# Performance work log

Measured on AMD Instinct MI355X. Metric: run time of the kernel, lower is better.

The kernel has to match this reference:

```python
"""Two consecutive layers of a conditioned hybrid autoregressive decoder trunk.

Inputs:
  x          (BATCH, SEQ, D_MODEL) float32  residual stream
  c          (BATCH, D_MODEL)      float32  per-sequence conditioning vector
  positions  (BATCH, SEQ)          int32    absolute token positions (rotary)
  plus all learned parameters (see setup_inputs).
Output:
  (BATCH, SEQ, D_MODEL) residual stream after DEPTH layers.

Every layer is a macaron triple of sub-layers: half-step SwiGLU FFN, token mixer,
half-step SwiGLU FFN. Each sub-layer is sandwich-normalised (RMSNorm before and
after) and adaLN-modulated by c (shift/scale on the pre-norm output, gate on the
post-norm output that is added to the residual).
Even layers: one combined input projection feeding parallel head groups of a
Mamba-2 SSD mixer and a LongNet-style dilated sliding-window attention; the two
outputs are concatenated into one output projection.
Odd layers: chunked gMLP spatial-gating unit with per-group causal 128x128
position-mixing matrices.
"""
import math
import jax, jax.numpy as jnp
from jax import lax
import numpy as np

D_MODEL = 2048
BATCH = 8
SEQ = 2048
DEPTH = 2

N_SUBLAYERS = 3
FFN_DIM = 5632
FFN_RES_WEIGHT = 0.5
MIXER_RES_WEIGHT = 1.0
NORM_EPS = 1e-6

SSD_HEADS = 32
SSD_HEAD_DIM = 64
SSD_WIDTH = SSD_HEADS * SSD_HEAD_DIM
SSD_GROUPS = 4
SSD_STATE = 128
SSD_CONV = 4
SSD_CHUNK = 128
SSD_BC_WIDTH = SSD_GROUPS * SSD_STATE
SSD_CONV_CH = SSD_WIDTH + 2 * SSD_BC_WIDTH

ATT_HEADS = 16
ATT_HEAD_DIM = 128
ATT_WIDTH = ATT_HEADS * ATT_HEAD_DIM
DILATED_PATTERNS = ((128, 1), (512, 4), (2048, 16))
ATT_BLOCK = 128
ROPE_THETA = 10000.0

HYB_SPLIT_SIZES = (SSD_WIDTH, SSD_CONV_CH, SSD_HEADS, ATT_WIDTH, ATT_WIDTH, ATT_WIDTH)
HYB_IN_WIDTH = SSD_WIDTH + SSD_CONV_CH + SSD_HEADS + 3 * ATT_WIDTH
HYB_OUT_WIDTH = SSD_WIDTH + ATT_WIDTH

SGU_WIDTH = 4096
SGU_GROUPS = 8
SGU_CHUNK = 128

N_HYB_LAYERS = (DEPTH + 1) // 2
N_SGU_LAYERS = DEPTH // 2


def rms_norm(x, g):
    x32 = x.astype(jnp.float32)
    y = x32 * lax.rsqrt(jnp.mean(x32 * x32, axis=-1, keepdims=True) + NORM_EPS)
    return (y * g.astype(jnp.float32)).astype(x.dtype)


def layer_norm(x, g, b):
    x32 = x.astype(jnp.float32)
    mu = jnp.mean(x32, axis=-1, keepdims=True)
    var = jnp.mean(jnp.square(x32 - mu), axis=-1, keepdims=True)
    y = (x32 - mu) * lax.rsqrt(var + NORM_EPS)
    return (y * g.astype(jnp.float32) + b.astype(jnp.float32)).astype(x.dtype)


def swiglu_ffn(h, w_gate, w_up, w_down):
    return (jax.nn.silu(h @ w_gate) * (h @ w_up)) @ w_down


def modulated_sublayer(x, mod, g_pre, g_post, res_weight, fn):
    shift, scale, gate = mod[:, 0, None, :], mod[:, 1, None, :], mod[:, 2, None, :]
    h = rms_norm(x, g_pre) * (1 + scale) + shift
    return x + res_weight * (1 + gate) * rms_norm(fn(h), g_post)


def apply_rope(t, positions):
    half = t.shape[-1] // 2
    inv_freq = ROPE_THETA ** (-jnp.arange(half, dtype=jnp.float32) / half)
    ang = positions.astype(jnp.float32)[..., None] * inv_freq
    cos = jnp.cos(ang)[:, :, None, :]
    sin = jnp.sin(ang)[:, :, None, :]
    t32 = t.astype(jnp.float32)
    t1, t2 = t32[..., :half], t32[..., half:]
    return jnp.concatenate([t1 * cos - t2 * sin, t2 * cos + t1 * sin], axis=-1).astype(t.dtype)


def causal_depthwise_conv(x, w, b):
    k = w.shape[0]
    out = lax.conv_general_dilated(
        x, w[:, None, :], window_strides=(1,), padding=((k - 1, 0),),
        dimension_numbers=("NWC", "WIO", "NWC"), feature_group_count=x.shape[-1])
    return out + b


def ssd_chunked_scan(x, dt, a, bmat, cmat):
    """Mamba-2 state-space duality, chunked form.
    x (B,S,H,P), dt (B,S,H), a (H,), bmat/cmat (B,S,G,N); all float32.
    Returns y (B,S,H,P)."""
    b, s, h, p = x.shape
    g, n = bmat.shape[2], bmat.shape[3]
    k = h // g
    cl = min(SSD_CHUNK, s)
    nc = s // cl
    xc = (x * dt[..., None]).reshape(b, nc, cl, g, k, p)
    adt = (a * dt).reshape(b, nc, cl, g, k).transpose(0, 3, 4, 1, 2)
    bc = bmat.reshape(b, nc, cl, g, n)
    cc = cmat.reshape(b, nc, cl, g, n)
    acs = jnp.cumsum(adt, axis=-1)
    causal = jnp.tril(jnp.ones((cl, cl), dtype=bool))
    seg = acs[..., :, None] - acs[..., None, :]
    decay = jnp.exp(jnp.where(causal, seg, -jnp.inf))
    cb = jnp.einsum("bclgn,bcsgn->bcgls", cc, bc)
    y_diag = jnp.einsum("bcgls,bgkcls,bcsgkp->bclgkp", cb, decay, xc)
    state_decay = jnp.exp(acs[..., -1:] - acs)
    states = jnp.einsum("bclgn,bgkcl,bclgkp->bcgkpn", bc, state_decay, xc)
    chunk_decay = jnp.exp(acs[..., -1])

    def step(carry, inp):
        st, dec = inp
        return carry * dec[..., None, None] + st, carry

    h0 = jnp.zeros((b, g, k, p, n), dtype=jnp.float32)
    _, prev = lax.scan(step, h0, (states.transpose(1, 0, 2, 3, 4, 5), chunk_decay.transpose(3, 0, 1, 2)))
    prev = prev.transpose(1, 0, 2, 3, 4, 5)
    y_off = jnp.einsum("bclgn,bcgkpn,bgkcl->bclgkp", cc, prev, jnp.exp(acs))
    return (y_diag + y_off).reshape(b, s, h, p)


def dilated_window_attention(q, k, v, window, dilation):
    """Causal dilated sliding window: query t attends to t, t-d, t-2d, ..., t-window.
    Keys are gathered by stride: positions are split into `dilation` residue classes,
    each a contiguous subsequence on which the pattern is a 129-key causal band,
    evaluated over 128-query blocks against (previous, current) key blocks.
    q,k,v: (B,S,H,dh). Returns normalised output (B,S,H,dh) f32 and log-denominator (B,S,H)."""
    b, s, h, dh = q.shape
    sub_len = s // dilation
    span = window // dilation
    blk = min(ATT_BLOCK, sub_len)
    nb = sub_len // blk

    def to_blocks(t):
        t = t.reshape(b, sub_len, dilation, h, dh).transpose(0, 2, 3, 1, 4)
        return t.reshape(b, dilation, h, nb, blk, dh)

    def with_prev(t):
        tp = jnp.concatenate([jnp.zeros_like(t[:, :, :, :1]), t], axis=3)
        return jnp.concatenate([tp[:, :, :, :-1], tp[:, :, :, 1:]], axis=4)

    qb = to_blocks(q)
    kw = with_prev(to_blocks(k))
    vw = with_prev(to_blocks(v))
    scores = jnp.einsum("brhnqd,brhnkd->brhnqk", qb, kw,
                        preferred_element_type=jnp.float32) * (dh ** -0.5)
    q_idx = jnp.arange(blk)[:, None] + blk
    k_idx = jnp.arange(2 * blk)[None, :]
    dist = q_idx - k_idx
    k_pos = jnp.arange(nb)[:, None, None] * blk - blk + k_idx[None]
    mask = (dist >= 0)[None] & (dist <= span)[None] & (k_pos >= 0)
    scores = jnp.where(mask, scores, -jnp.inf)
    lse = jax.nn.logsumexp(scores, axis=-1)
    probs = jnp.exp(scores - lse[..., None])
    out = jnp.einsum("brhnqk,brhnkd->brhnqd", probs, vw.astype(jnp.float32))
    out = out.reshape(b, dilation, h, sub_len, dh).transpose(0, 3, 1, 2, 4).reshape(b, s, h, dh)
    lse = lse.reshape(b, dilation, h, sub_len).transpose(0, 3, 1, 2).reshape(b, s, h)
    return out, lse


def hybrid_ssd_attention(h, positions, w_in, conv_w, conv_b, dt_bias, a_log, d_skip, ssd_norm_g, w_out):
    b, s, _ = h.shape
    proj = h @ w_in
    split_at = [int(i) for i in np.cumsum(HYB_SPLIT_SIZES)[:-1]]
    z, xbc, dt_raw, q, k, v = jnp.split(proj, split_at, axis=-1)
    xbc = jax.nn.silu(causal_depthwise_conv(xbc, conv_w, conv_b)).astype(jnp.float32)
    xs = xbc[..., :SSD_WIDTH].reshape(b, s, SSD_HEADS, SSD_HEAD_DIM)
    bm = xbc[..., SSD_WIDTH:SSD_WIDTH + SSD_BC_WIDTH].reshape(b, s, SSD_GROUPS, SSD_STATE)
    cm = xbc[..., SSD_WIDTH + SSD_BC_WIDTH:].reshape(b, s, SSD_GROUPS, SSD_STATE)
    dt = jax.nn.softplus(dt_raw.astype(jnp.float32) + dt_bias.astype(jnp.float32))
    a = -jnp.exp(a_log.astype(jnp.float32))
    y = ssd_chunked_scan(xs, dt, a, bm, cm) + xs * d_skip.astype(jnp.float32)[:, None]
    y = y.reshape(b, s, SSD_WIDTH) * jax.nn.silu(z.astype(jnp.float32))
    y_a = rms_norm(y, ssd_norm_g).astype(h.dtype)
    q = apply_rope(q.reshape(b, s, ATT_HEADS, ATT_HEAD_DIM), positions)
    k = apply_rope(k.reshape(b, s, ATT_HEADS, ATT_HEAD_DIM), positions)
    v = v.reshape(b, s, ATT_HEADS, ATT_HEAD_DIM)
    outs, lses = [], []
    for window, dilation in DILATED_PATTERNS:
        o, l = dilated_window_attention(q, k, v, window, dilation)
        outs.append(o)
        lses.append(l)
    weights = jax.nn.softmax(jnp.stack(lses, axis=0), axis=0)
    y_b = jnp.sum(weights[..., None] * jnp.stack(outs, axis=0), axis=0)
    y_b = y_b.reshape(b, s, ATT_WIDTH).astype(h.dtype)
    return jnp.concatenate([y_a, y_b], axis=-1) @ w_out


def chunked_sgu_mixer(h, w_in, b_in, ln_g, ln_b, w_spatial, b_spatial, w_out):
    b, s, _ = h.shape
    zz = jax.nn.gelu(h @ w_in + b_in)
    u, v = zz[..., :SGU_WIDTH], zz[..., SGU_WIDTH:]
    v = layer_norm(v, ln_g, ln_b)
    nc = s // SGU_CHUNK
    vc = v.reshape(b, nc, SGU_CHUNK, SGU_GROUPS, SGU_WIDTH // SGU_GROUPS)
    causal = jnp.tril(jnp.ones((SGU_CHUNK, SGU_CHUNK), dtype=bool))
    ws = jnp.where(causal, w_spatial, 0)
    mixed = jnp.einsum("gts,bcsgd->bctgd", ws, vc) + b_spatial.T[None, None, :, :, None]
    return (u * mixed.reshape(b, s, SGU_WIDTH)) @ w_out


def setup_inputs(seed: int = 0) -> dict:
    key = jax.random.key(seed)
    ks = iter(jax.random.split(key, 32))
    f32 = jnp.float32
    nrm = lambda shape, scale: jax.random.normal(next(ks), shape, f32) * scale
    x = nrm((BATCH, SEQ, D_MODEL), 1.0)
    c = nrm((BATCH, D_MODEL), 1.0)
    offsets = jax.random.randint(next(ks), (BATCH, 1), 0, 4096, dtype=jnp.int32)
    positions = offsets + jnp.arange(SEQ, dtype=jnp.int32)[None, :]
    w_mod = nrm((DEPTH, D_MODEL, N_SUBLAYERS * 3 * D_MODEL), 0.1 * D_MODEL ** -0.5)
    b_mod = nrm((DEPTH, N_SUBLAYERS * 3 * D_MODEL), 0.02)
    norm_pre = 1.0 + nrm((DEPTH, N_SUBLAYERS, D_MODEL), 0.02)
    norm_post = 1.0 + nrm((DEPTH, N_SUBLAYERS, D_MODEL), 0.02)
    ffn_w_gate = nrm((DEPTH, 2, D_MODEL, FFN_DIM), D_MODEL ** -0.5)
    ffn_w_up = nrm((DEPTH, 2, D_MODEL, FFN_DIM), D_MODEL ** -0.5)
    ffn_w_down = nrm((DEPTH, 2, FFN_DIM, D_MODEL), FFN_DIM ** -0.5)
    hyb_w_in = nrm((N_HYB_LAYERS, D_MODEL, HYB_IN_WIDTH), D_MODEL ** -0.5)
    hyb_conv_w = nrm((N_HYB_LAYERS, SSD_CONV, SSD_CONV_CH), SSD_CONV ** -0.5)
    hyb_conv_b = nrm((N_HYB_LAYERS, SSD_CONV_CH), 0.02)
    dt0 = jnp.exp(jax.random.uniform(next(ks), (N_HYB_LAYERS, SSD_HEADS), f32,
                                     minval=math.log(1e-3), maxval=math.log(1e-1)))
    hyb_dt_bias = dt0 + jnp.log(-jnp.expm1(-dt0))
    hyb_a_log = jnp.log(jax.random.uniform(next(ks), (N_HYB_LAYERS, SSD_HEADS), f32, minval=1.0, maxval=16.0))
    hyb_d_skip = 1.0 + nrm((N_HYB_LAYERS, SSD_HEADS), 0.1)
    hyb_norm_g = 1.0 + nrm((N_HYB_LAYERS, SSD_WIDTH), 0.02)
    hyb_w_out = nrm((N_HYB_LAYERS, HYB_OUT_WIDTH, D_MODEL), HYB_OUT_WIDTH ** -0.5)
    sgu_w_in = nrm((N_SGU_LAYERS, D_MODEL, 2 * SGU_WIDTH), D_MODEL ** -0.5)
    sgu_b_in = nrm((N_SGU_LAYERS, 2 * SGU_WIDTH), 0.02)
    sgu_ln_g = 1.0 + nrm((N_SGU_LAYERS, SGU_WIDTH), 0.02)
    sgu_ln_b = nrm((N_SGU_LAYERS, SGU_WIDTH), 0.02)
    sgu_w_spatial = nrm((N_SGU_LAYERS, SGU_GROUPS, SGU_CHUNK, SGU_CHUNK), SGU_CHUNK ** -0.5)
    sgu_b_spatial = 1.0 + nrm((N_SGU_LAYERS, SGU_GROUPS, SGU_CHUNK), 0.02)
    sgu_w_out = nrm((N_SGU_LAYERS, SGU_WIDTH, D_MODEL), SGU_WIDTH ** -0.5)
    return {"x": x, "c": c, "positions": positions, "w_mod": w_mod, "b_mod": b_mod,
            "norm_pre": norm_pre, "norm_post": norm_post,
            "ffn_w_gate": ffn_w_gate, "ffn_w_up": ffn_w_up, "ffn_w_down": ffn_w_down,
            "hyb_w_in": hyb_w_in, "hyb_conv_w": hyb_conv_w, "hyb_conv_b": hyb_conv_b,
            "hyb_dt_bias": hyb_dt_bias, "hyb_a_log": hyb_a_log, "hyb_d_skip": hyb_d_skip,
            "hyb_norm_g": hyb_norm_g, "hyb_w_out": hyb_w_out,
            "sgu_w_in": sgu_w_in, "sgu_b_in": sgu_b_in, "sgu_ln_g": sgu_ln_g, "sgu_ln_b": sgu_ln_b,
            "sgu_w_spatial": sgu_w_spatial, "sgu_b_spatial": sgu_b_spatial, "sgu_w_out": sgu_w_out}


def reference(x, c, positions, w_mod, b_mod, norm_pre, norm_post, ffn_w_gate, ffn_w_up, ffn_w_down,
              hyb_w_in, hyb_conv_w, hyb_conv_b, hyb_dt_bias, hyb_a_log, hyb_d_skip, hyb_norm_g, hyb_w_out,
              sgu_w_in, sgu_b_in, sgu_ln_g, sgu_ln_b, sgu_w_spatial, sgu_b_spatial, sgu_w_out):
    c_act = jax.nn.silu(c)
    for layer in range(DEPTH):
        mod = (c_act @ w_mod[layer] + b_mod[layer]).reshape(-1, N_SUBLAYERS, 3, D_MODEL)
        x = modulated_sublayer(
            x, mod[:, 0], norm_pre[layer, 0], norm_post[layer, 0], FFN_RES_WEIGHT,
            lambda h: swiglu_ffn(h, ffn_w_gate[layer, 0], ffn_w_up[layer, 0], ffn_w_down[layer, 0]))
        i = layer // 2
        if layer % 2 == 0:
            mixer = lambda h: hybrid_ssd_attention(
                h, positions, hyb_w_in[i], hyb_conv_w[i], hyb_conv_b[i], hyb_dt_bias[i],
                hyb_a_log[i], hyb_d_skip[i], hyb_norm_g[i], hyb_w_out[i])
        else:
            mixer = lambda h: chunked_sgu_mixer(
                h, sgu_w_in[i], sgu_b_in[i], sgu_ln_g[i], sgu_ln_b[i],
                sgu_w_spatial[i], sgu_b_spatial[i], sgu_w_out[i])
        x = modulated_sublayer(x, mod[:, 1], norm_pre[layer, 1], norm_post[layer, 1], MIXER_RES_WEIGHT, mixer)
        x = modulated_sublayer(
            x, mod[:, 2], norm_pre[layer, 2], norm_post[layer, 2], FFN_RES_WEIGHT,
            lambda h: swiglu_ffn(h, ffn_w_gate[layer, 1], ffn_w_up[layer, 1], ffn_w_down[layer, 1]))
    return x
```

## Files before the change

### kernel.hip

```cpp
#include <hip/hip_runtime.h>
#include <cstdio>
#include <cstdint>
#ifndef MK_N_LAUNCHES
#define MK_N_LAUNCHES 1
#endif
namespace pg8 {
#define PG8_LAS __attribute__((address_space(3)))
typedef unsigned short bf16_t;
typedef short bf16x8 __attribute__((ext_vector_type(8)));
typedef float f32x4 __attribute__((ext_vector_type(4)));
typedef unsigned u32x4 __attribute__((ext_vector_type(4)));
constexpr int BM = 256, BK = 64, HALF = 128, HTB = HALF * BK * 2  , STAGE_BYTES = 8 * HTB, NXCD = 8, WGM = 8;

__host__ __device__ __forceinline__ int lds_byte(int r, int c) { const int st = (r >> 4) * 2 + (c >> 5), rr = r & 15, cc = c & 31, ob = rr * 64 + cc * 2; return st * 1024 + (ob ^ (((ob >> 9) & 1) << 5)); }
__host__ __device__ __forceinline__ void stage_rc(int b, int& R, int& C) { const int st = b / 1024, sb = b % 1024, swz = sb ^ (((sb >> 9) & 1) << 5); R = (st >> 1) * 16 + swz / 64; C = (st & 1) * 32 + (swz % 64) / 2; }
__host__ __device__ __forceinline__ int perm32(int rho) { const int n = rho >> 4, i = rho & 15; return 8 * (i >> 2) + 4 * n + (i & 3); }

struct Unit { int pm, pn; };
struct Gemm { const bf16_t* A; const bf16_t* Bt; int M, N, K; };

struct StaticOrder {
    int nM, nN, nwg, G, c;
    __host__ __device__ void init(int M, int N, int G_, int c_) { nM = M / BM; nN = N / BM; nwg = nM * nN; G = G_; c = c_; }
    __host__ __device__ bool next(int i, Unit& u) const {
        const long L = (long)i * G + c; if (L >= nwg) return false;
        int wgid = (int)L; { const int q = nwg / NXCD, r = nwg % NXCD, xcd = wgid % NXCD, off = wgid / NXCD; wgid = (xcd < r ? xcd * (q + 1) : r * (q + 1) + (xcd - r) * q) + off; }
        const int nig = WGM * nN, gid = wgid / nig, fm = gid * WGM, gsz = (nM - fm) < WGM ? (nM - fm) : WGM;
        u.pm = fm + ((wgid % nig) % gsz); u.pn = (wgid % nig) / gsz; return true;
    }
    __device__ __forceinline__ void a_ready(const Unit&) const {}
    __device__ __forceinline__ void done(const Unit&) const {}
};

__device__ __forceinline__ unsigned cvt_pk_bf16(float lo, float hi) { unsigned r; asm volatile("v_cvt_pk_bf16_f32 %0, %1, %2" : "=v"(r) : "v"(lo), "v"(hi)); return r; }
__device__ __forceinline__ float fast_silu(float x) { return x * __builtin_amdgcn_rcpf(1.0f + __builtin_amdgcn_exp2f(-1.4426950408889634f * x)); }
__device__ __forceinline__ float fast_gelu_tanh(float x) { const float u = x * (0.7978845608028654f + 0.035677408136300125f * x * x); return x * __builtin_amdgcn_rcpf(1.0f + __builtin_amdgcn_exp2f(-2.8853900817779268f * u)); }

typedef float f32x2 __attribute__((ext_vector_type(2)));
__device__ __forceinline__ f32x2 gelu_tanh_pk(f32x2 x) { const f32x2 xx = x * x; const f32x2 t = x * (xx * (-0.1029432395800235f) + (-2.302208198144325f));
    f32x2 e; e.x = __builtin_amdgcn_exp2f(t.x); e.y = __builtin_amdgcn_exp2f(t.y); const f32x2 d = e + 1.0f; f32x2 r; r.x = __builtin_amdgcn_rcpf(d.x); r.y = __builtin_amdgcn_rcpf(d.y); return x * r; }
__device__ __forceinline__ f32x2 swiglu_pk(f32x2 g, f32x2 u) { const f32x2 t = g * (-1.4426950408889634f); f32x2 e; e.x = __builtin_amdgcn_exp2f(t.x); e.y = __builtin_amdgcn_exp2f(t.y); const f32x2 d = e + 1.0f;
    f32x2 r; r.x = __builtin_amdgcn_rcpf(d.x); r.y = __builtin_amdgcn_rcpf(d.y); return (g * u) * r; }
struct EpiPlain {
    static constexpr bool PERM = true, AFTER_DRAIN = false, MIDHOOK = false; static constexpr int NST = 16;
    bf16_t* O; int ldc;
    __device__ __forceinline__ void operator()(const f32x4 (&acc)[2][2][4][2], const Unit& u, int wr, int wc, int fr, int fq) const {
        const int row0 = u.pm * BM + wr * 64 + fr, col0 = u.pn * BM + wc * 32 + 8 * fq;
#pragma unroll
        for (int ai = 0; ai < 2; ++ai)
#pragma unroll
            for (int m = 0; m < 4; ++m) { bf16_t* rowp = O + (size_t)(row0 + ai * HALF + m * 16) * ldc + col0;
#pragma unroll
                for (int bj = 0; bj < 2; ++bj) { const f32x4 v0 = acc[ai][bj][m][0], v1 = acc[ai][bj][m][1];
                    u32x4 w; w.x = cvt_pk_bf16(v0[0], v0[1]); w.y = cvt_pk_bf16(v0[2], v0[3]); w.z = cvt_pk_bf16(v1[0], v1[1]); w.w = cvt_pk_bf16(v1[2], v1[3]);
                    *(u32x4*)(rowp + bj * HALF) = w; } }
    }
};
struct EpiPlainMid {
    static constexpr bool PERM = true, AFTER_DRAIN = false, MIDHOOK = true; static constexpr int NST = 16;
    bf16_t* O; int ldc; const PG8_LAS float* rs;
    __device__ __forceinline__ void operator()(const f32x4 (&acc)[2][2][4][2], const Unit& u, int wr, int wc, int fr, int fq) const {
        const int row0 = u.pm * BM + wr * 64 + fr, col0 = u.pn * BM + wc * 32 + 8 * fq;
#pragma unroll
        for (int ai = 0; ai < 2; ++ai)
#pragma unroll
            for (int m = 0; m < 4; ++m) { bf16_t* rowp = O + (size_t)(row0 + ai * HALF + m * 16) * ldc + col0;
#pragma unroll
                for (int bj = 0; bj < 2; ++bj) { const f32x4 v0 = acc[ai][bj][m][0], v1 = acc[ai][bj][m][1];
                    u32x4 w; w.x = cvt_pk_bf16(v0[0], v0[1]); w.y = cvt_pk_bf16(v0[2], v0[3]); w.z = cvt_pk_bf16(v1[0], v1[1]); w.w = cvt_pk_bf16(v1[2], v1[3]);
                    *(u32x4*)(rowp + bj * HALF) = w; } }
    }
    __device__ __forceinline__ void mid(f32x4 (&acc)[2][2][4][2], int ui, int wr, int fr) const {
#pragma unroll
        for (int ai = 0; ai < 2; ++ai)
#pragma unroll
            for (int m = 0; m < 4; ++m) { const float r = rs[ui * BM + ai * HALF + wr * 64 + m * 16 + fr];
#pragma unroll
                for (int bj = 0; bj < 2; ++bj)
#pragma unroll
                    for (int n = 0; n < 2; ++n) acc[ai][bj][m][n] = acc[ai][bj][m][n] * r; }
    }
};
struct EpiSwiGLU {
    static constexpr bool PERM = true, AFTER_DRAIN = false, MIDHOOK = false; static constexpr int NST = 8;
    bf16_t* O; int ldc;
    __device__ __forceinline__ void operator()(const f32x4 (&acc)[2][2][4][2], const Unit& u, int wr, int wc, int fr, int fq) const {
        const int row0 = u.pm * BM + wr * 64 + fr, col0 = u.pn * HALF + wc * 32 + 8 * fq;
#pragma unroll
        for (int ai = 0; ai < 2; ++ai)
#pragma unroll
            for (int m = 0; m < 4; ++m) { bf16_t* rowp = O + (size_t)(row0 + ai * HALF + m * 16) * ldc + col0;
                const f32x4 g0 = acc[ai][0][m][0], g1 = acc[ai][0][m][1], u0 = acc[ai][1][m][0], u1 = acc[ai][1][m][1];
                const f32x2 ha = swiglu_pk((f32x2){g0[0], g0[1]}, (f32x2){u0[0], u0[1]}), hb = swiglu_pk((f32x2){g0[2], g0[3]}, (f32x2){u0[2], u0[3]}), hc = swiglu_pk((f32x2){g1[0], g1[1]}, (f32x2){u1[0], u1[1]}), hd = swiglu_pk((f32x2){g1[2], g1[3]}, (f32x2){u1[2], u1[3]});
                u32x4 w; w.x = cvt_pk_bf16(ha.x, ha.y); w.y = cvt_pk_bf16(hb.x, hb.y); w.z = cvt_pk_bf16(hc.x, hc.y); w.w = cvt_pk_bf16(hd.x, hd.y);
                *(u32x4*)(rowp) = w; }
    }
};
struct EpiGelu {
    static constexpr bool PERM = true, AFTER_DRAIN = false, MIDHOOK = false; static constexpr int NST = 16;
    bf16_t* O; int ldc; const float* bias; float* stats; int stat_tile0;
    __device__ __forceinline__ void operator()(const f32x4 (&acc)[2][2][4][2], const Unit& u, int wr, int wc, int fr, int fq) const {
        const int row0 = u.pm * BM + wr * 64 + fr, col0 = u.pn * BM + wc * 32 + 8 * fq;
        f32x4 bv[2][2];
#pragma unroll
        for (int bj = 0; bj < 2; ++bj)
#pragma unroll
            for (int n = 0; n < 2; ++n) bv[bj][n] = *(const f32x4*)(bias + col0 + bj * HALF + 4 * n);
        const bool st = u.pn >= stat_tile0;
#pragma unroll
        for (int ai = 0; ai < 2; ++ai)
#pragma unroll
            for (int m = 0; m < 4; ++m) { const int r = row0 + ai * HALF + m * 16; bf16_t* rowp = O + (size_t)r * ldc + col0; f32x2 a1 = (f32x2){0.f, 0.f}, a2 = a1;
#pragma unroll
                for (int bj = 0; bj < 2; ++bj) { const f32x4 v0 = acc[ai][bj][m][0] + bv[bj][0], v1 = acc[ai][bj][m][1] + bv[bj][1];
                    const f32x2 g0 = gelu_tanh_pk((f32x2){v0[0], v0[1]}), g1 = gelu_tanh_pk((f32x2){v0[2], v0[3]}), g2 = gelu_tanh_pk((f32x2){v1[0], v1[1]}), g3 = gelu_tanh_pk((f32x2){v1[2], v1[3]});
                    a1 += (g0 + g1) + (g2 + g3); a2 += (g0 * g0 + g1 * g1) + (g2 * g2 + g3 * g3);
                    u32x4 w; w.x = cvt_pk_bf16(g0.x, g0.y); w.y = cvt_pk_bf16(g1.x, g1.y); w.z = cvt_pk_bf16(g2.x, g2.y); w.w = cvt_pk_bf16(g3.x, g3.y);
                    *(u32x4*)(rowp + bj * HALF) = w; }
                float s1 = a1.x + a1.y, s2 = a2.x + a2.y;
                if (st) { s1 += __shfl_xor(s1, 16); s1 += __shfl_xor(s1, 32); s2 += __shfl_xor(s2, 16); s2 += __shfl_xor(s2, 32);
                    if (fq == 0) { float* sp = stats + ((size_t)r * 64 + (u.pn - stat_tile0) * 4 + wc) * 2; sp[0] = s1; sp[1] = s2; } } }
    }
};
struct EpiHyb {
    static constexpr bool PERM = true, AFTER_DRAIN = false, MIDHOOK = false; static constexpr int NST = 16;
    unsigned char* big; const int* pos;
    float qscale;
    __device__ __forceinline__ void operator()(const f32x4 (&acc)[2][2][4][2], const Unit& u, int wr, int wc, int fr, int fq) const {
        const int row0 = u.pm * BM + wr * 64 + fr; const int pn = u.pn;
        if (pn < 20 || (pn >= 36 && pn < 44)) {
            const size_t boff = pn < 8 ? (size_t)0 : (pn < 20 ? ((size_t)363 << 20) : ((size_t)192 << 20)); const int ldc = (pn >= 8 && pn < 20) ? 3072 : 2048, ct = pn < 8 ? pn : (pn < 20 ? pn - 8 : pn - 36);
            bf16_t* base = (bf16_t*)(big + boff);
            const int col0 = ct * BM + wc * 32 + 8 * fq;
#pragma unroll
            for (int ai = 0; ai < 2; ++ai)
#pragma unroll
                for (int m = 0; m < 4; ++m) { bf16_t* rowp = base + (size_t)(row0 + ai * HALF + m * 16) * ldc + col0;
#pragma unroll
                    for (int bj = 0; bj < 2; ++bj) { const f32x4 v0 = acc[ai][bj][m][0], v1 = acc[ai][bj][m][1];
                        u32x4 w; w.x = cvt_pk_bf16(v0[0], v0[1]); w.y = cvt_pk_bf16(v0[2], v0[3]); w.z = cvt_pk_bf16(v1[0], v1[1]); w.w = cvt_pk_bf16(v1[2], v1[3]);
                        *(u32x4*)(rowp + bj * HALF) = w; } }
        } else if (pn < 36) {
            const bool isq = pn < 28; bf16_t* base = (bf16_t*)(big + (isq ? ((size_t)64 << 20) : ((size_t)128 << 20))); const int t = isq ? pn - 20 : pn - 28; const float sc = isq ? qscale : 1.0f;
            const int cp = wc * 32 + 8 * fq;
            const int head = 2 * t + (cp >> 6), jj = cp & 63;
            float fr8[8];
#pragma unroll
            for (int e = 0; e < 8; ++e) fr8[e] = exp2f(-(float)(jj + e) * (13.287712379549449f / 64.0f)) * 0.15915494309189535f;
            int pv[8];
#pragma unroll
            for (int ai = 0; ai < 2; ++ai)
#pragma unroll
                for (int m = 0; m < 4; ++m) pv[ai * 4 + m] = pos[row0 + ai * HALF + m * 16];
#pragma unroll
            for (int ai = 0; ai < 2; ++ai)
#pragma unroll
                for (int m = 0; m < 4; ++m) { const int r = row0 + ai * HALF + m * 16; const float pf = (float)pv[ai * 4 + m];
                    float cs[8], sn[8];
#pragma unroll
                    for (int e = 0; e < 8; ++e) { const float rev = __builtin_amdgcn_fractf(pf * fr8[e]); cs[e] = __builtin_amdgcn_cosf(rev); sn[e] = __builtin_amdgcn_sinf(rev); }
                    float o1[8], o2[8];
#pragma unroll
                    for (int n = 0; n < 2; ++n)
#pragma unroll
                        for (int j = 0; j < 4; ++j) { const float t1 = acc[ai][0][m][n][j], t2 = acc[ai][1][m][n][j]; const int e = 4 * n + j;
                            o1[e] = (t1 * cs[e] - t2 * sn[e]) * sc; o2[e] = (t2 * cs[e] + t1 * sn[e]) * sc; }
                    bf16_t* rowp = base + (size_t)r * 2048 + head * 128 + jj;
                    u32x4 w; w.x = cvt_pk_bf16(o1[0], o1[1]); w.y = cvt_pk_bf16(o1[2], o1[3]); w.z = cvt_pk_bf16(o1[4], o1[5]); w.w = cvt_pk_bf16(o1[6], o1[7]);
                    *(u32x4*)(rowp) = w;
                    w.x = cvt_pk_bf16(o2[0], o2[1]); w.y = cvt_pk_bf16(o2[2], o2[3]); w.z = cvt_pk_bf16(o2[4], o2[5]); w.w = cvt_pk_bf16(o2[6], o2[7]);
                    *(u32x4*)(rowp + 64) = w; }
        }
    }
};
template <class Epi, class Sched, bool ALIGN_EPI = false, bool SP2 = false>
__device__ __forceinline__ void gemm_phase(PG8_LAS unsigned char* lds, const Gemm g, const Sched& S, const Epi& E) {
    const int tid = threadIdx.x, wid = __builtin_amdgcn_readfirstlane(tid >> 6), lane = tid & 63, wr = wid >> 2, wc = wid & 3, fr = lane & 15, fq = lane >> 4;
    const int K = g.K, nt = K / BK;
    unsigned voffA[2], voffB[2];
#pragma unroll
    for (int i = 0; i < 2; ++i) { int R, C; stage_rc(tid * 16 + i * 8192, R, C); const int Rb = Epi::PERM ? ((R & ~31) + perm32(R & 31)) : R;
        voffA[i] = (unsigned)(R * K + C) * 2u; voffB[i] = (unsigned)(Rb * K + C) * 2u; }
    const size_t kstep = (size_t)(BK * 2);
    const size_t hstep = (size_t)HALF * K * 2;
    const size_t tstep = 2 * hstep;
    const unsigned ldsw = (unsigned)wid * 1024u;
    const int aoff = lds_byte(wr * 64 + fr, fq * 8), boff = lds_byte(wc * 32 + fr, fq * 8);
#define PG8_SA(b, h) (((b) * 2 + (h)) * HTB)
#define PG8_SB(b, h) ((4 + (b) * 2 + (h)) * HTB)
#define PG8_STAGE(bufoff, gbase, voff) do { _Pragma("unroll") for (int _i = 0; _i < 2; ++_i) \
        __builtin_amdgcn_global_load_lds((const unsigned*)((const char*)(gbase) + (voff)[_i]), (PG8_LAS unsigned*)(lds + (bufoff) + ldsw + _i * 8192), 16, 0, 0); } while (0)
#define PG8_LDA(dst, b, h) do { _Pragma("unroll") for (int m = 0; m < 4; ++m) _Pragma("unroll") for (int k = 0; k < 2; ++k) dst[m][k] = *(const PG8_LAS bf16x8*)(lds + PG8_SA(b, h) + aoff + m * 2048 + k * 1024); } while (0)
#define PG8_LDB(dst, b, h) do { _Pragma("unroll") for (int n = 0; n < 2; ++n) _Pragma("unroll") for (int k = 0; k < 2; ++k) dst[n][k] = *(const PG8_LAS bf16x8*)(lds + PG8_SB(b, h) + boff + n * 2048 + k * 1024); } while (0)
#define PG8_MMA(ai, bj, At, Bt) do { __builtin_amdgcn_s_setprio(1); _Pragma("unroll") for (int m = 0; m < 4; ++m) _Pragma("unroll") for (int n = 0; n < 2; ++n) _Pragma("unroll") for (int k = 0; k < 2; ++k) \
        acc[ai][bj][m][n] = __builtin_amdgcn_mfma_f32_16x16x32_bf16(Bt[n][k], At[m][k], acc[ai][bj][m][n], 0, 0, 0); __builtin_amdgcn_s_setprio(0); } while (0)
#define PG8_WAIT_V(n) asm volatile("s_waitcnt vmcnt(" #n ")" ::: "memory")
#define PG8_WAIT_L(n) asm volatile("s_waitcnt lgkmcnt(" #n ")" ::: "memory")
#define PG8_BAR __builtin_amdgcn_s_barrier()
#define PG8_SCHED __builtin_amdgcn_sched_barrier(0)
    Unit cur, nxt; int ui = 0;
    if (!S.next(0, cur)) return;
    f32x4 acc[2][2][4][2];
#pragma unroll
    for (int a = 0; a < 2; ++a)
#pragma unroll
        for (int b = 0; b < 2; ++b)
#pragma unroll
            for (int m = 0; m < 4; ++m)
#pragma unroll
                for (int n = 0; n < 2; ++n) acc[a][b][m][n] = (f32x4){0.f, 0.f, 0.f, 0.f};
    bf16x8 At[4][2], B0[2][2], B1[2][2];
    const char* cA = (const char*)g.A + (size_t)cur.pm * tstep; const char* cB = (const char*)g.Bt + (size_t)cur.pn * tstep;
    S.a_ready(cur);
    if constexpr (SP2) {
        PG8_STAGE(PG8_SB(0, 0), cB, voffB); PG8_STAGE(PG8_SB(0, 1), cB + hstep, voffB); PG8_STAGE(PG8_SA(0, 0), cA, voffA); PG8_STAGE(PG8_SA(0, 1), cA + hstep, voffA);
        if (wr == 1) PG8_BAR;
        PG8_WAIT_V(2); PG8_BAR;
        PG8_STAGE(PG8_SB(1, 0), cB + kstep, voffB); PG8_STAGE(PG8_SA(1, 0), cA + kstep, voffA); PG8_STAGE(PG8_SB(1, 1), cB + hstep + kstep, voffB);
        PG8_WAIT_V(6); PG8_BAR;
    } else {
        PG8_STAGE(PG8_SB(0, 0), cB, voffB); PG8_STAGE(PG8_SA(0, 0), cA, voffA); PG8_STAGE(PG8_SB(0, 1), cB + hstep, voffB); PG8_STAGE(PG8_SA(0, 1), cA + hstep, voffA);
        if (wr == 1) PG8_BAR;
        PG8_WAIT_V(4); PG8_BAR;
        PG8_STAGE(PG8_SB(1, 0), cB + kstep, voffB); PG8_STAGE(PG8_SA(1, 0), cA + kstep, voffA); PG8_STAGE(PG8_SB(1, 1), cB + hstep + kstep, voffB);
        PG8_WAIT_V(6); PG8_BAR;
    }
    for (;;) {
        const bool has_next = S.next(ui + 1, nxt);
        const char* nA = has_next ? (const char*)g.A + (size_t)nxt.pm * tstep : cA; const char* nB = has_next ? (const char*)g.Bt + (size_t)nxt.pn * tstep : cB;
        for (int t = 0; t < nt; t += 2) {
            const bool last = (t == nt - 2);
            const char* a1 = cA + (size_t)(t + 1) * kstep;
            const char* a2 = last ? nA : cA + (size_t)(t + 2) * kstep; const char* b2 = last ? nB : cB + (size_t)(t + 2) * kstep;
            const char* a3 = a2 + kstep; const char* b3 = b2 + kstep;
            if constexpr (Epi::MIDHOOK) { if (t == (nt >> 1)) E.mid(acc, ui, wr, fr); }
            if (last && has_next) S.a_ready(nxt);
            if constexpr (SP2) {
            PG8_LDB(B0, 0, 0); PG8_LDB(B1, 0, 1); PG8_SCHED; PG8_LDA(At, 0, 0); PG8_STAGE(PG8_SA(1, 1), a1 + hstep, voffA);
            PG8_WAIT_V(8); PG8_WAIT_L(0); PG8_BAR; PG8_MMA(0, 0, At, B0); PG8_MMA(0, 1, At, B1); PG8_BAR; PG8_SCHED;
            PG8_LDA(At, 0, 1); PG8_STAGE(PG8_SB(0, 0), b2, voffB); PG8_STAGE(PG8_SB(0, 1), b2 + hstep, voffB); PG8_STAGE(PG8_SA(0, 0), a2, voffA);
            PG8_WAIT_V(8); PG8_WAIT_L(0); PG8_BAR; PG8_MMA(1, 0, At, B0); PG8_MMA(1, 1, At, B1); PG8_BAR; PG8_SCHED;
            PG8_LDB(B0, 1, 0); PG8_LDB(B1, 1, 1); PG8_SCHED; PG8_LDA(At, 1, 0); PG8_STAGE(PG8_SA(0, 1), a2 + hstep, voffA);
            PG8_WAIT_V(8); PG8_WAIT_L(0); PG8_BAR; PG8_MMA(0, 0, At, B0); PG8_MMA(0, 1, At, B1); PG8_BAR; PG8_SCHED;
            PG8_LDA(At, 1, 1); PG8_STAGE(PG8_SB(1, 0), b3, voffB); PG8_STAGE(PG8_SB(1, 1), b3 + hstep, voffB); PG8_STAGE(PG8_SA(1, 0), a3, voffA);
            PG8_WAIT_V(8); PG8_WAIT_L(0); PG8_BAR; PG8_MMA(1, 0, At, B0); PG8_MMA(1, 1, At, B1); PG8_BAR; PG8_SCHED;
            } else {
            PG8_LDB(B0, 0, 0); PG8_SCHED; PG8_LDA(At, 0, 0); PG8_STAGE(PG8_SA(1, 1), a1 + hstep, voffA);
            PG8_WAIT_L(8); PG8_BAR; PG8_WAIT_L(0); PG8_MMA(0, 0, At, B0); PG8_BAR; PG8_SCHED;
            PG8_LDB(B1, 0, 1); PG8_STAGE(PG8_SB(0, 0), b2, voffB);
            PG8_BAR; PG8_WAIT_L(0); PG8_MMA(0, 1, At, B1); PG8_BAR;
            PG8_LDA(At, 0, 1); PG8_STAGE(PG8_SA(0, 0), a2, voffA);
            PG8_BAR; PG8_WAIT_L(0); PG8_MMA(1, 0, At, B0); PG8_BAR; PG8_SCHED;
            PG8_STAGE(PG8_SB(0, 1), b2 + hstep, voffB);
            PG8_WAIT_V(6); PG8_BAR; PG8_MMA(1, 1, At, B1); PG8_BAR;
            PG8_LDB(B0, 1, 0); PG8_SCHED; PG8_LDA(At, 1, 0); PG8_STAGE(PG8_SA(0, 1), a2 + hstep, voffA);
            PG8_WAIT_L(8); PG8_BAR; PG8_WAIT_L(0); PG8_MMA(0, 0, At, B0); PG8_BAR; PG8_SCHED;
            PG8_LDB(B1, 1, 1); PG8_STAGE(PG8_SB(1, 0), b3, voffB);
            PG8_BAR; PG8_WAIT_L(0); PG8_MMA(0, 1, At, B1); PG8_BAR;
            PG8_LDA(At, 1, 1); PG8_STAGE(PG8_SA(1, 0), a3, voffA);
            PG8_BAR; PG8_WAIT_L(0); PG8_MMA(1, 0, At, B0); PG8_BAR; PG8_SCHED;
            PG8_STAGE(PG8_SB(1, 1), b3 + hstep, voffB);
            PG8_WAIT_V(6); PG8_BAR; PG8_MMA(1, 1, At, B1); PG8_BAR;
            }
        }
        if constexpr (ALIGN_EPI) { if (wr == 0) PG8_BAR; }
        if constexpr (!Epi::AFTER_DRAIN) { E(acc, cur, wr, wc, fr, fq); S.done(cur); }
        if (!has_next) break;
#pragma unroll
        for (int a = 0; a < 2; ++a)
#pragma unroll
            for (int b = 0; b < 2; ++b)
#pragma unroll
                for (int m = 0; m < 4; ++m)
#pragma unroll
                    for (int n = 0; n < 2; ++n) acc[a][b][m][n] = (f32x4){0.f, 0.f, 0.f, 0.f};
        cur = nxt; cA = nA; cB = nB; ++ui;
        if constexpr (ALIGN_EPI) { if (wr == 1) PG8_BAR; }
    }
    PG8_WAIT_V(0);
    if constexpr (!ALIGN_EPI) { if (wr == 0) PG8_BAR; }
    PG8_BAR;
    if constexpr (Epi::AFTER_DRAIN) { E.fused(acc, cur, wr, wc, fr, fq, lds, wid, lane); S.done(cur); }
#undef PG8_SA
#undef PG8_SB
#undef PG8_STAGE
#undef PG8_LDA
#undef PG8_LDB
#undef PG8_MMA
#undef PG8_WAIT_V
#undef PG8_WAIT_L
#undef PG8_BAR
#undef PG8_SCHED
}
}

constexpr int NWAVES = 8;
constexpr int NPHASE = 23;
constexpr int N_LAUNCHES = MK_N_LAUNCHES;
static_assert(N_LAUNCHES == 1 || N_LAUNCHES == NPHASE, "MK_N_LAUNCHES is 1 or NPHASE");
constexpr int BATCH = 8, SEQ = 2048, D = 2048, FF = 5632, M = BATCH * SEQ;
constexpr int HYB_N = 45 * 256;
constexpr float NORM_EPS = 1e-6f;
constexpr float QSCALE = 0.08838834764831845f * 1.4426950408889634f;

constexpr size_t MiB = 1u << 20;
constexpr size_t WS_CTL = 0, CTL_ZERO_BYTES = 1 * MiB;
constexpr size_t WS_MODV = 1 * MiB;
constexpr size_t MODV_N = 2 * 3 * 8 * 2048;
constexpr size_t WS_ROPE = 3 * MiB;
constexpr size_t WS_WGU = 11 * MiB, WGU_SZ = 44 * MiB;
constexpr size_t WS_WDN = 187 * MiB, WDN_SZ = 22 * MiB;
constexpr size_t WS_WHIN = 275 * MiB, WS_WHOUT = 320 * MiB, WS_WSIN = 336 * MiB, WS_WSOUT = 368 * MiB;
constexpr size_t WS_H = 384 * MiB, WS_F = 448 * MiB, WS_BIG = 512 * MiB;
constexpr size_t WS_HID = WS_BIG;
constexpr size_t WS_Z = WS_BIG, WS_Q = WS_BIG + 64 * MiB, WS_K = WS_BIG + 128 * MiB, WS_V = WS_BIG + 192 * MiB, WS_XBCC = WS_BIG + 256 * MiB, WS_LSE = WS_BIG + 352 * MiB;
constexpr size_t WS_DT = WS_BIG + 355 * MiB, WS_DTS = WS_BIG + 357 * MiB, WS_ACS = WS_BIG + 359 * MiB, WS_SSQ = WS_BIG + 361 * MiB, WS_XBC = WS_BIG + 363 * MiB, WS_A2H = WS_XBC;
constexpr size_t WS_O1 = WS_F, WS_O2 = WS_H;
constexpr int UV_LD = 8192 + 256;
constexpr size_t WS_UV = WS_BIG, WS_A2S = WS_BIG + 264 * MiB, WS_VSTAT = WS_BIG + 392 * MiB;
constexpr size_t WS_XB = WS_BIG + 522 * MiB;
constexpr size_t WS_END = WS_XB + 64 * MiB;
static_assert(WS_A2H + 128 * MiB <= WS_XB && WS_LSE + 3 * MiB <= WS_DT && WS_A2S + 128 * MiB <= WS_VSTAT && WS_VSTAT + 8 * MiB <= WS_XB && WS_UV + (size_t)M * UV_LD * 2 <= WS_A2S && WS_HID + (size_t)M * FF * 2 <= WS_END, "ws map");
constexpr int CW_TMO = 0, CW_CODE = 1, CW_BAR = 4096;

constexpr int RING_OFF = 0, RING_BYTES = 131072;
constexpr int LDS_BYTES = 163840;
constexpr int LDSCTL_OFF = LDS_BYTES - 512, MISC_OFF = LDSCTL_OFF + 320;

#define GAS __attribute__((address_space(1)))
#define LAS __attribute__((address_space(3)))
typedef unsigned short bf16;
typedef unsigned v4u __attribute__((ext_vector_type(4)));
typedef unsigned v2u __attribute__((ext_vector_type(2)));
typedef float f32x4 __attribute__((ext_vector_type(4)));
typedef GAS unsigned gu32;
typedef short bf16x8 __attribute__((ext_vector_type(8)));
typedef short s16x4 __attribute__((ext_vector_type(4)));
#define RLX_AGENT __ATOMIC_RELAXED, __HIP_MEMORY_SCOPE_AGENT
#define LDS_WAIT() asm volatile("s_waitcnt lgkmcnt(0)" ::: "memory")
#define VM_WAIT() asm volatile("s_waitcnt vmcnt(0)" ::: "memory")
__device__ __forceinline__ float bf2f(unsigned short b) { return __uint_as_float(((unsigned)b) << 16); }
__device__ __forceinline__ float bflo(unsigned w) { return __uint_as_float(w << 16); }
__device__ __forceinline__ float bfhi(unsigned w) { return __uint_as_float(w & 0xffff0000u); }
__device__ __forceinline__ unsigned pk2(float lo, float hi) { return pg8::cvt_pk_bf16(lo, hi); }
__device__ __forceinline__ unsigned short f2bf(float f) { return (unsigned short)(pg8::cvt_pk_bf16(f, 0.f) & 0xffffu); }
__device__ __forceinline__ float wave_sum(float v) {
#pragma unroll
    for (int o = 1; o < 64; o <<= 1) v += __shfl_xor(v, o);
    return v;
}
__device__ __forceinline__ float wave_max(float v) {
#pragma unroll
    for (int o = 1; o < 64; o <<= 1) v = fmaxf(v, __shfl_xor(v, o));
    return v;
}
__device__ __forceinline__ float silu_f(float x) { return x / (1.0f + __expf(-x)); }

#define XB_TMO      128
#define XB_XCNT(j)  (256  + 64 * (j))
#define XB_XSUB(j)  (1280 + 64 * (j))
#define XB_XGEN(j)  (2304 + 64 * (j))
#define XB_TOP      3328
#define XB_TOPGEN   3392
#define XCD_BAR_WORDS 3456
#define XB_SPIN_CAP (1u << 18)

__device__ __forceinline__ unsigned xb_ld(unsigned* p)              { return __hip_atomic_load(p, __ATOMIC_RELAXED, __HIP_MEMORY_SCOPE_AGENT); }
__device__ __forceinline__ unsigned xb_add(unsigned* p, unsigned v) { return __hip_atomic_fetch_add(p, v, __ATOMIC_RELAXED, __HIP_MEMORY_SCOPE_AGENT); }
__device__ __forceinline__ unsigned xb_xcc_id() { return (unsigned)__builtin_amdgcn_s_getreg((3 << 11) | 20) & 0xFu; }
#define XB_SPIN(cond, bar) do { unsigned _sp = 0; while (cond) { __builtin_amdgcn_s_sleep(1); \
    if ((++_sp & 255u) == 0u) { if (xb_ld(&(bar)[XB_TMO])) break; if (_sp > XB_SPIN_CAP) { atomicAdd(&(bar)[XB_TMO], 1u); break; } } } } while (0)

struct XcdBarrier {
    unsigned* bar; unsigned x;
    volatile LAS unsigned* st;
};

__device__ __forceinline__ XcdBarrier xcd_barrier_post(unsigned* bar, volatile LAS unsigned* st) {
    XcdBarrier b; b.bar = bar; b.x = xb_xcc_id(); b.st = st;
    if (threadIdx.x == 0) (void)xb_add(&bar[XB_XCNT(b.x)], 1u);
    return b;
}
__device__ __forceinline__ void xcd_barrier_complete(unsigned* bar, unsigned x, unsigned& nloc, unsigned& nx) {
    const unsigned G = gridDim.x * gridDim.y * gridDim.z;
    unsigned sum, cnt, mine, sp = 0u;
    for (;;) {
        sum = 0u; cnt = 0u; mine = 0u;
#pragma unroll
        for (unsigned j = 0; j < 16; ++j) { const unsigned c = xb_ld(&bar[XB_XCNT(j)]); sum += c; cnt += (c > 0u) ? 1u : 0u; mine = (j == x) ? c : mine; }
        if (sum == G) break;
        __builtin_amdgcn_s_sleep(1);
        if ((++sp & 255u) == 0u) { if (xb_ld(&bar[XB_TMO])) break; if (sp > XB_SPIN_CAP) { atomicAdd(&bar[XB_TMO], 1u); break; } }
    }
    nloc = mine > 0u ? mine : 1u; nx = cnt > 0u ? cnt : 1u;
}

__device__ __forceinline__ void xcd_barrier(const XcdBarrier& b) {
    asm volatile("s_waitcnt vmcnt(0)" ::: "memory");
    __syncthreads();
    if (threadIdx.x == 0) {
        unsigned* bar = b.bar;
        __builtin_amdgcn_s_waitcnt(0);
        unsigned nloc = b.st[0], nx = b.st[1];
        if (nloc == 0u) { xcd_barrier_complete(bar, b.x, nloc, nx); b.st[0] = nloc; b.st[1] = nx; }
        const unsigned old = xb_add(&bar[XB_XSUB(b.x)], 1u);
        const unsigned gen = old / nloc;
        if (old + 1u == (gen + 1u) * nloc) {
            __builtin_amdgcn_fence(__ATOMIC_RELEASE, "agent");
            asm volatile("s_waitcnt vmcnt(0)" ::: "memory");
            const unsigned og = xb_add(&bar[XB_TOP], 1u);
            const unsigned tg = og / nx;
            if (og + 1u == (tg + 1u) * nx) xb_add(&bar[XB_TOPGEN], 1u);
            else XB_SPIN(xb_ld(&bar[XB_TOPGEN]) == tg, bar);
            __builtin_amdgcn_fence(__ATOMIC_ACQUIRE, "agent");
            xb_add(&bar[XB_XGEN(b.x)], 1u);
            asm volatile("s_waitcnt vmcnt(0)" ::: "memory");
        } else {
            XB_SPIN(xb_ld(&bar[XB_XGEN(b.x)]) == gen, bar);
            __builtin_amdgcn_fence(__ATOMIC_ACQUIRE, "agent");
            asm volatile("s_waitcnt vmcnt(0)" ::: "memory");
        }
    }
    __syncthreads();
}

struct Frame {
    LAS unsigned char* lds;
    volatile LAS unsigned* MISC;
    gu32* ctl;
    int tid, lane, wave;
    int vcu, G;
    unsigned char* ws;
};

__device__ __forceinline__ void transpose_item(const float* W, int N, int K, bf16* WT, int k0, int n0, int drow0, LAS float* scr, int lane, const float* kscale = nullptr) {
    float tv[32];
#pragma unroll
    for (int i = 0; i < 32; ++i) { const int kk = 2 * i + (lane >> 5); tv[i] = W[(size_t)(k0 + kk) * N + n0 + (lane & 31)]; }
#pragma unroll
    for (int i = 0; i < 32; ++i) { const int kk = 2 * i + (lane >> 5); scr[kk * 33 + (lane & 31)] = kscale ? tv[i] * kscale[k0 + kk] : tv[i]; }
    LDS_WAIT(); asm volatile("" ::: "memory");
    const int c = lane & 7;
#pragma unroll
    for (int j = 0; j < 4; ++j) { const int n = (lane >> 3) + 8 * j; const LAS float* s = scr + (8 * c) * 33 + n;
        v4u o; o.x = pk2(s[0 * 33], s[1 * 33]); o.y = pk2(s[2 * 33], s[3 * 33]); o.z = pk2(s[4 * 33], s[5 * 33]); o.w = pk2(s[6 * 33], s[7 * 33]);
        *(GAS v4u*)(WT + (size_t)(drow0 + n) * K + k0 + 8 * c) = o; }
    LDS_WAIT(); asm volatile("" ::: "memory");
}
__device__ __forceinline__ void transpose_item64(const float* W, int N, int K, bf16* WT, int k0, int n0, int drowA, int drowB, LAS float* scr, int lane, const float* kscale = nullptr) {
    float tv[64];
#pragma unroll
    for (int i = 0; i < 64; ++i) tv[i] = W[(size_t)(k0 + i) * N + n0 + lane];
#pragma unroll
    for (int i = 0; i < 64; ++i) scr[i * 65 + lane] = kscale ? tv[i] * kscale[k0 + i] : tv[i];
    LDS_WAIT(); asm volatile("" ::: "memory");
    const int c = lane & 7;
#pragma unroll
    for (int j = 0; j < 8; ++j) { const int n = (lane >> 3) + 8 * j; const LAS float* s = scr + (8 * c) * 65 + n;
        v4u o; o.x = pk2(s[0 * 65], s[1 * 65]); o.y = pk2(s[2 * 65], s[3 * 65]); o.z = pk2(s[4 * 65], s[5 * 65]); o.w = pk2(s[6 * 65], s[7 * 65]);
        const int drow = n < 32 ? drowA + n : drowB + (n - 32);
        *(GAS v4u*)(WT + (size_t)drow * K + k0 + 8 * c) = o; }
    LDS_WAIT(); asm volatile("" ::: "memory");
}
__device__ __forceinline__ int hyb_in_row(int n0) {
    if (n0 < 5120) return n0;
    if (n0 < 5152) return 44 * 256;
    int c, base;
    if (n0 < 7200) { c = n0 - 5152; base = 20 * 256; } else if (n0 < 9248) { c = n0 - 7200; base = 28 * 256; } else return 36 * 256 + (n0 - 9248);
    const int head = c >> 7, d = c & 127, half = d >> 6, j = d & 63;
    return base + (head >> 1) * 256 + half * 128 + (head & 1) * 64 + j;
}
__device__ __forceinline__ void p0_prologue(Frame& F, const float* const* in) {
    const float* c_in = in[1]; const float* w_mod = in[3]; const float* b_mod = in[4]; const float* norm_pre = in[5]; const float* norm_post = in[6];
    float* SHIFT = (float*)(F.ws + WS_MODV); float* APRE = SHIFT + MODV_N; float* APOST = APRE + MODV_N;
    {
        LAS float* ca = (LAS float*)(F.lds);
        LAS float* red = (LAS float*)(F.lds + 65536);
        for (int e = F.tid; e < 8 * 2048; e += NWAVES * 64) { const int b = e >> 11, k = e & 2047; const float v = c_in[e]; ca[k * 8 + b] = v / (1.0f + expf(-v)); }
        __syncthreads();
        for (int item = blockIdx.x; item < 256; item += F.G) {
            const int n0 = item * 144, l = n0 / 18432, nl = n0 % 18432; const bool act = F.lane < 36;
            f32x4 acc[8];
#pragma unroll
            for (int b = 0; b < 8; ++b) acc[b] = (f32x4){0.f, 0.f, 0.f, 0.f};
            const float* wp = w_mod + ((size_t)l * 2048 + F.wave * 256) * 18432 + nl + 4 * (act ? F.lane : 0);
#pragma unroll 8
            for (int k = 0; k < 256; ++k) { const f32x4 wv = *(const f32x4*)(wp + (size_t)k * 18432); const LAS f32x4* cp = (const LAS f32x4*)(ca + (F.wave * 256 + k) * 8); const f32x4 c0 = cp[0], c1 = cp[1];
                acc[0] += wv * c0[0]; acc[1] += wv * c0[1]; acc[2] += wv * c0[2]; acc[3] += wv * c0[3]; acc[4] += wv * c1[0]; acc[5] += wv * c1[1]; acc[6] += wv * c1[2]; acc[7] += wv * c1[3]; }
            if (act) {
#pragma unroll
                for (int b = 0; b < 8; ++b) *(LAS f32x4*)(red + (F.wave * 8 + b) * 144 + 4 * F.lane) = acc[b]; }
            __syncthreads();
            for (int e = F.tid; e < 8 * 144; e += NWAVES * 64) { const int b = e / 144, cl = e % 144, n = nl + cl; float s = b_mod[l * 18432 + n];
#pragma unroll
                for (int w = 0; w < 8; ++w) s += red[(w * 8 + b) * 144 + cl];
                const int sub = n / 6144, kind = (n % 6144) >> 11, d = n & 2047; const size_t idx = ((size_t)(l * 3 + sub) * 8 + b) * 2048 + d; const int gi = (l * 3 + sub) * 2048 + d;
                if (kind == 0) SHIFT[idx] = s; else if (kind == 1) APRE[idx] = norm_pre[gi] * (1.0f + s); else APOST[idx] = (sub == 1 ? 1.0f : 0.5f) * (1.0f + s) * norm_post[gi]; }
            __syncthreads();
        }
    }
    {
        __syncthreads();
        LAS float* scr = (LAS float*)(F.lds + F.wave * 16640);
        const int gw = F.vcu * NWAVES + F.wave, NGW = F.G * NWAVES;
        constexpr int I_F = 32 * 88, I_HIN = 32 * 176, I_DT = 32, I_O = 64 * 32, I_SIN = 32 * 128;
        constexpr int NITEMS = 12 * I_F + I_HIN + I_DT + I_O + I_SIN + I_O;
        for (int it = gw; it < NITEMS; it += NGW) {
            int r = NITEMS - 1 - it;
            if (r < 12 * I_F) {
                const int f = r / (3 * I_F), which = (r / I_F) % 3, q = r % I_F;
                if (which < 2) { const int kb = q / 88, n0 = (q % 88) * 64; const float* W = (which == 0 ? in[7] : in[8]) + (size_t)f * 2048 * 5632; const int dr = (n0 >> 7) * 256 + which * 128 + (n0 & 127);
                    transpose_item64(W, 5632, 2048, (bf16*)(F.ws + WS_WGU + f * WGU_SZ), kb * 64, n0, dr, dr + 32, scr, F.lane); }
                else { const int kb = q / 32, n0 = (q % 32) * 64; transpose_item64(in[9] + (size_t)f * 5632 * 2048, 2048, 5632, (bf16*)(F.ws + WS_WDN + f * WDN_SZ), kb * 64, n0, n0, n0 + 32, scr, F.lane); }
                continue; }
            r -= 12 * I_F;
            if (r < I_HIN) { const int kb = r / 176, p_ = r % 176, n0 = p_ < 80 ? 64 * p_ : 5152 + 64 * (p_ - 80);
                transpose_item64(in[10], 11296, 2048, (bf16*)(F.ws + WS_WHIN), kb * 64, n0, hyb_in_row(n0), hyb_in_row(n0 + 32), scr, F.lane); continue; } r -= I_HIN;
            if (r < I_DT) { transpose_item(in[10], 11296, 2048, (bf16*)(F.ws + WS_WHIN), r * 64, 5120, hyb_in_row(5120), scr, F.lane); continue; } r -= I_DT;
            if (r < I_O) { const int kb = r / 32, n0 = (r % 32) * 64; transpose_item64(in[17], 2048, 4096, (bf16*)(F.ws + WS_WHOUT), kb * 64, n0, n0, n0 + 32, scr, F.lane, kb < 32 ? in[16] : nullptr); continue; } r -= I_O;
            if (r < I_SIN) { const int kb = r / 128, n0 = (r % 128) * 64; transpose_item64(in[18], 8192, 2048, (bf16*)(F.ws + WS_WSIN), kb * 64, n0, n0, n0 + 32, scr, F.lane); continue; } r -= I_SIN;
            { const int kb = r / 32, n0 = (r % 32) * 64; transpose_item64(in[24], 2048, 4096, (bf16*)(F.ws + WS_WSOUT), kb * 64, n0, n0, n0 + 32, scr, F.lane); }
        }
    }
}

template <bool HAS_F, bool HAS_H, bool XIN16, bool XOUT16>
__device__ __forceinline__ void rowpass(Frame& F, const void* xin_, void* xout_, const bf16* fbuf, const float* apost, const float* apre, const float* shift, bf16* hout) {
    const int gw = F.vcu * NWAVES + F.wave;
    for (int rb = gw; rb < M / 8; rb += F.G * NWAVES) {
        const int r0 = rb * 8, b = r0 >> 11;
        f32x4 ap[8], pr[8], sh[8];
#pragma unroll
        for (int j = 0; j < 8; ++j) { const int c = 4 * F.lane + 256 * j;
            if (HAS_F) ap[j] = *(const f32x4*)(apost + b * 2048 + c);
            if (HAS_H) { pr[j] = *(const f32x4*)(apre + b * 2048 + c); sh[j] = *(const f32x4*)(shift + b * 2048 + c); } }
        for (int rr = 0; rr < 8; ++rr) {
            const size_t r = (size_t)(r0 + rr);
            f32x4 xv[8];
#pragma unroll
            for (int j = 0; j < 8; ++j) { const size_t o = r * D + 4 * F.lane + 256 * j;
                if (XIN16) { const v2u w = *(const v2u*)((const bf16*)xin_ + o); xv[j] = (f32x4){bflo(w.x), bfhi(w.x), bflo(w.y), bfhi(w.y)}; } else xv[j] = *(const f32x4*)((const float*)xin_ + o); }
            if (HAS_F) {
                f32x4 fv[8]; float ss = 0.f;
#pragma unroll
                for (int j = 0; j < 8; ++j) { const v2u w = *(const v2u*)(fbuf + r * D + 4 * F.lane + 256 * j); fv[j] = (f32x4){bflo(w.x), bfhi(w.x), bflo(w.y), bfhi(w.y)};
                    ss += (fv[j][0] * fv[j][0] + fv[j][1] * fv[j][1]) + (fv[j][2] * fv[j][2] + fv[j][3] * fv[j][3]); }
                const float rstd = rsqrtf(wave_sum(ss) * (1.0f / D) + NORM_EPS);
#pragma unroll
                for (int j = 0; j < 8; ++j) { xv[j] = xv[j] + ap[j] * fv[j] * rstd; const size_t o = r * D + 4 * F.lane + 256 * j;
                    if (XOUT16) { v2u w; w.x = pk2(xv[j][0], xv[j][1]); w.y = pk2(xv[j][2], xv[j][3]); *(v2u*)((bf16*)xout_ + o) = w; } else *(f32x4*)((float*)xout_ + o) = xv[j]; }
            }
            if (HAS_H) {
                float ss = 0.f;
#pragma unroll
                for (int j = 0; j < 8; ++j) ss += (xv[j][0] * xv[j][0] + xv[j][1] * xv[j][1]) + (xv[j][2] * xv[j][2] + xv[j][3] * xv[j][3]);
                const float rstd = rsqrtf(wave_sum(ss) * (1.0f / D) + NORM_EPS);
#pragma unroll
                for (int j = 0; j < 8; ++j) { const f32x4 hv = xv[j] * rstd * pr[j] + sh[j]; v2u w; w.x = pk2(hv[0], hv[1]); w.y = pk2(hv[2], hv[3]); *(v2u*)(hout + r * D + 4 * F.lane + 256 * j) = w; }
            }
        }
    }
}

__device__ __forceinline__ void dt_minigemm(Frame& F, const bf16* Hb, const bf16* Wt, float* DT) {
    const int gw = F.vcu * NWAVES + F.wave, fr = F.lane & 15, fq = F.lane >> 4;
    for (int it = gw; it < M / 8; it += F.G * NWAVES) {
        const int rb = it >> 1, ch = it & 1;
        const bf16* ap = Hb + (size_t)(16 * rb + fr) * 2048 + 8 * fq; const bf16* bp = Wt + (size_t)(16 * ch + fr) * 2048 + 8 * fq;
        f32x4 a0 = (f32x4){0.f, 0.f, 0.f, 0.f};
#pragma unroll 16
        for (int ks = 0; ks < 64; ++ks) { const bf16x8 av = *(const bf16x8*)(ap + 32 * ks), wv = *(const bf16x8*)(bp + 32 * ks); a0 = __builtin_amdgcn_mfma_f32_16x16x32_bf16(av, wv, a0, 0, 0, 0); }
#pragma unroll
        for (int rg = 0; rg < 4; ++rg) DT[(size_t)(16 * rb + 4 * fq + rg) * 32 + 16 * ch + fr] = a0[rg];
    }
}

__device__ __forceinline__ void ssd_prepass(Frame& F, const float* const* in) {
    const float* conv_w = in[11]; const float* conv_b = in[12];
    const bf16* __restrict__ XBC = (const bf16*)(F.ws + WS_XBC); bf16* __restrict__ XC = (bf16*)(F.ws + WS_XBCC); const float* DT = (const float*)(F.ws + WS_DT); float* DTS = (float*)(F.ws + WS_DTS); float* ACS = (float*)(F.ws + WS_ACS);
    const int gw = F.vcu * NWAVES + F.wave;
    for (int it = gw; it < 1536 + 128; it += F.G * NWAVES) {
        if (it < 1536) {
            const int b = it / 192, rem = it % 192, slab = rem >> 5, run = rem & 31, ch = slab * 512 + 8 * F.lane, t0 = run * 64;
            float wt[4][8], bs[8];
#pragma unroll
            for (int j = 0; j < 4; ++j) { const f32x4 a = *(const f32x4*)(conv_w + j * 3072 + ch), c = *(const f32x4*)(conv_w + j * 3072 + ch + 4); wt[j][0] = a[0]; wt[j][1] = a[1]; wt[j][2] = a[2]; wt[j][3] = a[3]; wt[j][4] = c[0]; wt[j][5] = c[1]; wt[j][6] = c[2]; wt[j][7] = c[3]; }
            { const f32x4 a = *(const f32x4*)(conv_b + ch), c = *(const f32x4*)(conv_b + ch + 4); bs[0] = a[0]; bs[1] = a[1]; bs[2] = a[2]; bs[3] = a[3]; bs[4] = c[0]; bs[5] = c[1]; bs[6] = c[2]; bs[7] = c[3]; }
            const bf16* src = XBC + (size_t)(b * 2048 + t0) * 3072 + ch; bf16* dst = XC + (size_t)(b * 2048 + t0) * 3072 + ch;
            pg8::f32x2 wv[4][4], bv2[4], q0[4], q1[4], q2[4];
#pragma unroll
            for (int e = 0; e < 4; ++e) { bv2[e] = (pg8::f32x2){bs[2 * e], bs[2 * e + 1]};
#pragma unroll
                for (int j = 0; j < 4; ++j) wv[j][e] = (pg8::f32x2){wt[j][2 * e], wt[j][2 * e + 1]}; }
#define CV_UNPACK(dst, v) do { dst[0] = (pg8::f32x2){bflo((v).x), bfhi((v).x)}; dst[1] = (pg8::f32x2){bflo((v).y), bfhi((v).y)}; dst[2] = (pg8::f32x2){bflo((v).z), bfhi((v).z)}; dst[3] = (pg8::f32x2){bflo((v).w), bfhi((v).w)}; } while (0)
            { v4u h0 = (v4u){0u, 0u, 0u, 0u}, h1 = h0, h2 = h0;
              if (t0 > 0) { h0 = *(const v4u*)(src - 3 * 3072); h1 = *(const v4u*)(src - 2 * 3072); h2 = *(const v4u*)(src - 3072); }
              CV_UNPACK(q0, h0); CV_UNPACK(q1, h1); CV_UNPACK(q2, h2); }
            v4u rn[8];
#pragma unroll
            for (int i = 0; i < 8; ++i) rn[i] = *(const v4u*)(src + (size_t)i * 3072);
            for (int tb = 0; tb < 64; tb += 8) {
                v4u rw[8];
#pragma unroll
                for (int i = 0; i < 8; ++i) rw[i] = rn[i];
                if (tb + 8 < 64) {
#pragma unroll
                    for (int i = 0; i < 8; ++i) rn[i] = *(const v4u*)(src + (size_t)(tb + 8 + i) * 3072); }
#pragma unroll
                for (int i = 0; i < 8; ++i) { pg8::f32x2 q3[4]; CV_UNPACK(q3, rw[i]); pg8::f32x2 o[4];
#pragma unroll
                    for (int e = 0; e < 4; ++e) { const pg8::f32x2 c = bv2[e] + wv[0][e] * q0[e] + wv[1][e] * q1[e] + wv[2][e] * q2[e] + wv[3][e] * q3[e];
                        const pg8::f32x2 t = c * (-1.4426950408889634f); pg8::f32x2 ex; ex.x = __builtin_amdgcn_exp2f(t.x); ex.y = __builtin_amdgcn_exp2f(t.y); const pg8::f32x2 d = ex + 1.0f;
                        pg8::f32x2 r; r.x = __builtin_amdgcn_rcpf(d.x); r.y = __builtin_amdgcn_rcpf(d.y); o[e] = c * r; q0[e] = q1[e]; q1[e] = q2[e]; q2[e] = q3[e]; }
                    v4u ov; ov.x = pk2(o[0].x, o[0].y); ov.y = pk2(o[1].x, o[1].y); ov.z = pk2(o[2].x, o[2].y); ov.w = pk2(o[3].x, o[3].y);
                    *(v4u*)(dst + (size_t)(tb + i) * 3072) = ov; }
            }
#undef CV_UNPACK
        } else {
            const int bc = it - 1536, h = F.lane & 31; const size_t row0 = (size_t)bc * 128;
            if (F.lane < 32) { const float a = -expf(in[14][h]), dtb = in[13][h]; float cum = 0.f;
                float rnx[16];
#pragma unroll
                for (int i = 0; i < 16; ++i) rnx[i] = DT[(row0 + i) * 32 + h];
                for (int l0 = 0; l0 < 128; l0 += 16) { float rv[16];
#pragma unroll
                    for (int i = 0; i < 16; ++i) rv[i] = rnx[i];
                    if (l0 + 16 < 128) {
#pragma unroll
                        for (int i = 0; i < 16; ++i) rnx[i] = DT[(row0 + l0 + 16 + i) * 32 + h]; }
#pragma unroll
                    for (int i = 0; i < 16; ++i) { const float raw = rv[i] + dtb; const float dt = fmaxf(raw, 0.f) + __logf(1.0f + __expf(-fabsf(raw))); cum += a * dt; DTS[(row0 + l0 + i) * 32 + h] = dt; ACS[(row0 + l0 + i) * 32 + h] = cum; } } }
        }
    }
}
constexpr int SS_BP = 288, SS_CP = 272, SS_XP = 160;
constexpr int SS_BM = 0, SS_CM = 128 * SS_BP, SS_XR = SS_CM + 128 * SS_CP, SS_XW = SS_XR + 128 * SS_XP, SS_ST = SS_XW + 128 * SS_XP, SS_ACS = SS_ST + 128 * SS_XP, SS_DT = SS_ACS + 512;
static_assert(SS_DT + 512 <= LDSCTL_OFF, "ssd LDS map");
__device__ __forceinline__ bf16x8 ld_perm(const LAS unsigned char* p) { const v2u lo = *(const LAS v2u*)p, hi = *(const LAS v2u*)(p + 32); return __builtin_bit_cast(bf16x8, (v4u){lo.x, lo.y, hi.x, hi.y}); }
__device__ __forceinline__ bf16x8 ld_tr2(const LAS unsigned char* p, int pitch16) { const s16x4 lo = __builtin_amdgcn_ds_read_tr16_b64_v4i16((LAS s16x4*)p); const s16x4 hi = __builtin_amdgcn_ds_read_tr16_b64_v4i16((LAS s16x4*)(p + pitch16)); return __builtin_shufflevector(lo, hi, 0, 1, 2, 3, 4, 5, 6, 7); }
__device__ __forceinline__ void ssd_unit_mfma(Frame& F, int b, int h, const float* const* in) {
    const bf16* XC = (const bf16*)(F.ws + WS_XBCC); const float* DTS = (const float*)(F.ws + WS_DTS); const float* ACS = (const float*)(F.ws + WS_ACS); const bf16* Z = (const bf16*)(F.ws + WS_Z); bf16* A2 = (bf16*)(F.ws + WS_A2H); float* SSQ = (float*)(F.ws + WS_SSQ);
    LAS unsigned char* Bm = F.lds + SS_BM; LAS unsigned char* Cm = F.lds + SS_CM; LAS unsigned char* Xr = F.lds + SS_XR; LAS unsigned char* Xw = F.lds + SS_XW; LAS unsigned char* ST = F.lds + SS_ST;
    LAS float* acsS = (LAS float*)(F.lds + SS_ACS); LAS float* dtS = (LAS float*)(F.lds + SS_DT);
    const int w = F.wave, lane = F.lane, fr = lane & 15, fq = lane >> 4, tid = F.tid, g = h >> 3;
    const int trow = 4 * fq + ((lane & 15) >> 2), tcol = (lane & 3) * 8;
    const float dsk = in[15][h];
    f32x4 S[4];
#pragma unroll
    for (int i = 0; i < 4; ++i) S[i] = (f32x4){0.f, 0.f, 0.f, 0.f};
    v4u pfb[4], pfc[4], pfx[2]; float pdt[2], pacs[2], pacsL = 0.f, pdtl = 0.f, pacsl = 0.f;
#define SSD_LOAD(c) do { const size_t row0_ = (size_t)b * 2048 + (size_t)(c) * 128; \
        _Pragma("unroll") for (int j = 0; j < 4; ++j) { const int cc = tid + 512 * j, l = cc >> 4, ch = cc & 15; pfb[j] = *(const v4u*)(XC + (row0_ + l) * 3072 + 2048 + g * 128 + ch * 8); pfc[j] = *(const v4u*)(XC + (row0_ + l) * 3072 + 2560 + g * 128 + ch * 8); } \
        _Pragma("unroll") for (int j = 0; j < 2; ++j) { const int cc = tid + 512 * j, l = cc >> 3, ch = cc & 7; pfx[j] = *(const v4u*)(XC + (row0_ + l) * 3072 + h * 64 + ch * 8); pdt[j] = DTS[(row0_ + l) * 32 + h]; pacs[j] = ACS[(row0_ + l) * 32 + h]; } \
        pacsL = ACS[(row0_ + 127) * 32 + h]; if (tid < 128) { pdtl = DTS[(row0_ + tid) * 32 + h]; pacsl = ACS[(row0_ + tid) * 32 + h]; } } while (0)
    SSD_LOAD(0);
    for (int c = 0; c < 16; ++c) {
        __syncthreads();
#pragma unroll
        for (int i = 0; i < 4; ++i) { const int nb = 4 * (w & 1) + i, pb = w >> 1; v2u sv; sv.x = pk2(S[i][0], S[i][1]); sv.y = pk2(S[i][2], S[i][3]); *(LAS v2u*)(ST + (16 * nb + fr) * SS_XP + (16 * pb + 4 * fq) * 2) = sv; }
#pragma unroll
        for (int j = 0; j < 4; ++j) { const int cc = tid + 512 * j, l = cc >> 4, ch = cc & 15; *(LAS v4u*)(Bm + l * SS_BP + ch * 16) = pfb[j]; *(LAS v4u*)(Cm + l * SS_CP + ch * 16) = pfc[j]; }
#pragma unroll
        for (int j = 0; j < 2; ++j) { const int cc = tid + 512 * j, l = cc >> 3, ch = cc & 7; *(LAS v4u*)(Xr + l * SS_XP + ch * 16) = pfx[j]; const float wl = pdt[j] * __expf(pacsL - pacs[j]);
            v4u xw; xw.x = pk2(bflo(pfx[j].x) * wl, bfhi(pfx[j].x) * wl); xw.y = pk2(bflo(pfx[j].y) * wl, bfhi(pfx[j].y) * wl); xw.z = pk2(bflo(pfx[j].z) * wl, bfhi(pfx[j].z) * wl); xw.w = pk2(bflo(pfx[j].w) * wl, bfhi(pfx[j].w) * wl);
            *(LAS v4u*)(Xw + l * SS_XP + ch * 16) = xw; }
        if (tid < 128) { acsS[tid] = pacsl; dtS[tid] = pdtl; }
        const float eL = __expf(pacsL);
        __syncthreads();
        const int l = 16 * w + fr; const size_t zrow = ((size_t)b * 2048 + (size_t)c * 128 + l) * 2048 + h * 64 + 4 * fq;
        v2u zv[4];
#pragma unroll
        for (int pb = 0; pb < 4; ++pb) zv[pb] = *(const v2u*)(Z + zrow + 16 * pb);
        asm volatile("" ::: "memory");
        if (c + 1 < 16) SSD_LOAD(c + 1);
        bf16x8 cf[4];
#pragma unroll
        for (int ks = 0; ks < 4; ++ks) cf[ks] = ld_perm(Cm + l * SS_CP + (32 * ks + 4 * fq) * 2);
        f32x4 acc[4];
#pragma unroll
        for (int pb = 0; pb < 4; ++pb) acc[pb] = (f32x4){0.f, 0.f, 0.f, 0.f};
        {
            bf16x8 sfA[4], sfB[4];
#define SSD_LDS_ST(dst, ks_) _Pragma("unroll") for (int pb = 0; pb < 4; ++pb) dst[pb] = ld_tr2(ST + (32 * (ks_) + trow) * SS_XP + 32 * pb + tcol, 16 * SS_XP)
#define SSD_MMA_ST(src, ks_) _Pragma("unroll") for (int pb = 0; pb < 4; ++pb) acc[pb] = __builtin_amdgcn_mfma_f32_16x16x32_bf16(src[pb], cf[ks_], acc[pb], 0, 0, 0)
            SSD_LDS_ST(sfA, 0); SSD_MMA_ST(sfA, 0); SSD_LDS_ST(sfB, 1); SSD_MMA_ST(sfB, 1); SSD_LDS_ST(sfA, 2); SSD_MMA_ST(sfA, 2); SSD_LDS_ST(sfB, 3); SSD_MMA_ST(sfB, 3);
#undef SSD_LDS_ST
#undef SSD_MMA_ST
        }
        const float acs_l = acsS[l], el = __expf(acs_l);
#pragma unroll
        for (int pb = 0; pb < 4; ++pb) acc[pb] = acc[pb] * el;
#pragma unroll
        for (int kk = 0; kk < 4; ++kk) if (2 * kk <= w) {
            const int sa = 32 * kk, hasb = (2 * kk + 1 <= w), sb = hasb ? sa + 16 : sa;
            f32x4 ga = (f32x4){0.f, 0.f, 0.f, 0.f}, gb = ga;
#pragma unroll
            for (int ks = 0; ks < 4; ++ks) { const bf16x8 fa = ld_perm(Bm + (sa + fr) * SS_BP + (32 * ks + 4 * fq) * 2); ga = __builtin_amdgcn_mfma_f32_16x16x32_bf16(fa, cf[ks], ga, 0, 0, 0);
                if (hasb) { const bf16x8 fb = ld_perm(Bm + (sb + fr) * SS_BP + (32 * ks + 4 * fq) * 2); gb = __builtin_amdgcn_mfma_f32_16x16x32_bf16(fb, cf[ks], gb, 0, 0, 0); } }
            const f32x4 aa = *(const LAS f32x4*)(acsS + sa + 4 * fq), da = *(const LAS f32x4*)(dtS + sa + 4 * fq), ab = *(const LAS f32x4*)(acsS + sb + 4 * fq), db = *(const LAS f32x4*)(dtS + sb + 4 * fq);
#pragma unroll
            for (int rg = 0; rg < 4; ++rg) { const int s1 = sa + 4 * fq + rg, s2 = sa + 16 + 4 * fq + rg;
                ga[rg] = (s1 <= l) ? ga[rg] * __expf(acs_l - aa[rg]) * da[rg] : 0.f; gb[rg] = (hasb && s2 <= l) ? gb[rg] * __expf(acs_l - ab[rg]) * db[rg] : 0.f; }
            v4u mw; mw.x = pk2(ga[0], ga[1]); mw.y = pk2(ga[2], ga[3]); mw.z = pk2(gb[0], gb[1]); mw.w = pk2(gb[2], gb[3]);
            const bf16x8 mf = __builtin_bit_cast(bf16x8, mw);
            bf16x8 xf[4];
#pragma unroll
            for (int pb = 0; pb < 4; ++pb) { const s16x4 lo = __builtin_amdgcn_ds_read_tr16_b64_v4i16((LAS s16x4*)(Xr + (sa + trow) * SS_XP + 32 * pb + tcol)); const s16x4 hi = __builtin_amdgcn_ds_read_tr16_b64_v4i16((LAS s16x4*)(Xr + (sb + trow) * SS_XP + 32 * pb + tcol));
                xf[pb] = __builtin_shufflevector(lo, hi, 0, 1, 2, 3, 4, 5, 6, 7); }
#pragma unroll
            for (int pb = 0; pb < 4; ++pb) acc[pb] = __builtin_amdgcn_mfma_f32_16x16x32_bf16(xf[pb], mf, acc[pb], 0, 0, 0);
        }
        float ssq = 0.f; const size_t arow = ((size_t)b * 2048 + (size_t)c * 128 + l) * 4096 + h * 64 + 4 * fq;
#pragma unroll
        for (int pb = 0; pb < 4; ++pb) { const v2u xr = *(const LAS v2u*)(Xr + l * SS_XP + (16 * pb + 4 * fq) * 2);
            const float y0 = (acc[pb][0] + bflo(xr.x) * dsk) * pg8::fast_silu(bflo(zv[pb].x)), y1 = (acc[pb][1] + bfhi(xr.x) * dsk) * pg8::fast_silu(bfhi(zv[pb].x));
            const float y2 = (acc[pb][2] + bflo(xr.y) * dsk) * pg8::fast_silu(bflo(zv[pb].y)), y3 = (acc[pb][3] + bfhi(xr.y) * dsk) * pg8::fast_silu(bfhi(zv[pb].y));
            ssq += (y0 * y0 + y1 * y1) + (y2 * y2 + y3 * y3);
            v2u o; o.x = pk2(y0, y1); o.y = pk2(y2, y3); *(v2u*)(A2 + arow + 16 * pb) = o; }
        ssq += __shfl_xor(ssq, 16); ssq += __shfl_xor(ssq, 32);
        if (fq == 0) SSQ[((size_t)b * 2048 + (size_t)c * 128 + l) * 32 + h] = ssq;
        f32x4 sacc[4];
#pragma unroll
        for (int i = 0; i < 4; ++i) sacc[i] = (f32x4){0.f, 0.f, 0.f, 0.f};
        {
            bf16x8 uA[5], uB[5];
#define SSD_LDS_UP(dst, ks_) do { dst[4] = ld_tr2(Xw + (32 * (ks_) + trow) * SS_XP + 32 * (w >> 1) + tcol, 16 * SS_XP); _Pragma("unroll") for (int i = 0; i < 4; ++i) dst[i] = ld_tr2(Bm + (32 * (ks_) + trow) * SS_BP + 32 * (4 * (w & 1) + i) + tcol, 16 * SS_BP); } while (0)
#define SSD_MMA_UP(src) _Pragma("unroll") for (int i = 0; i < 4; ++i) sacc[i] = __builtin_amdgcn_mfma_f32_16x16x32_bf16(src[4], src[i], sacc[i], 0, 0, 0)
            SSD_LDS_UP(uA, 0); SSD_MMA_UP(uA); SSD_LDS_UP(uB, 1); SSD_MMA_UP(uB); SSD_LDS_UP(uA, 2); SSD_MMA_UP(uA); SSD_LDS_UP(uB, 3); SSD_MMA_UP(uB);
#undef SSD_LDS_UP
#undef SSD_MMA_UP
        }
#pragma unroll
        for (int i = 0; i < 4; ++i) S[i] = S[i] * eL + sacc[i];
    }
#undef SSD_LOAD
    __syncthreads();
}
constexpr int ATT_PITCH = 288;
constexpr int ATT_VOFF = 256 * ATT_PITCH;
template <int I0, int I1, bool FUSE>
__device__ __forceinline__ void attn_phase_mfma(Frame& F) {
    const bf16* Q = (const bf16*)(F.ws + WS_Q); const bf16* Kb = (const bf16*)(F.ws + WS_K); const bf16* Vb = (const bf16*)(F.ws + WS_V); float* LSE = (float*)(F.ws + WS_LSE);
    const int w = F.wave, lane = F.lane, fr = lane & 15, fq = lane >> 4, tid = F.tid;
    constexpr int SLOT = 128 * ATT_PITCH;
    for (int ci = blockIdx.x; ci < 256; ci += F.G) {
        const int bh = ci >> 1, half = ci & 1, b = bh >> 4, hd = bh & 15;
        v4u pk[4], pv[4]; bf16x8 qn[4];
#define ATT_UNIT(i, pt, r, n) do { if ((i) < 8) { pt = 0; r = 0; n = 8 * half + (i); } else if ((i) < 16) { pt = 1; r = 2 * half + (((i) - 8) >> 2); n = ((i) - 8) & 3; } else { pt = 2; r = 8 * half + ((i) - 16); n = 0; } } while (0)
#define ATT_LOADBLK(dil_, r_, nb_) do { _Pragma("unroll") for (int j = 0; j < 4; ++j) { const int c = tid + 512 * j, kj = c >> 4, ch = c & 15; const size_t off = (size_t)(b * 2048 + (dil_) * (128 * (nb_) + kj) + (r_)) * 2048 + hd * 128 + ch * 8; pk[j] = *(const v4u*)(Kb + off); pv[j] = *(const v4u*)(Vb + off); } } while (0)
#define ATT_STOREBLK(slot_) do { _Pragma("unroll") for (int j = 0; j < 4; ++j) { const int c = tid + 512 * j, kj = c >> 4, ch = c & 15; *(LAS v4u*)(F.lds + (slot_) * SLOT + kj * ATT_PITCH + ch * 16) = pk[j]; *(LAS v4u*)(F.lds + ATT_VOFF + (slot_) * SLOT + kj * ATT_PITCH + ch * 16) = pv[j]; } } while (0)
#define ATT_ZEROBLK(slot_) do { _Pragma("unroll") for (int j = 0; j < 4; ++j) { const int c = tid + 512 * j, kj = c >> 4, ch = c & 15; *(LAS v4u*)(F.lds + (slot_) * SLOT + kj * ATT_PITCH + ch * 16) = (v4u){0u, 0u, 0u, 0u}; *(LAS v4u*)(F.lds + ATT_VOFF + (slot_) * SLOT + kj * ATT_PITCH + ch * 16) = (v4u){0u, 0u, 0u, 0u}; } } while (0)
        __syncthreads();
        { int pt, r, n; ATT_UNIT(I0, pt, r, n); const int dil0 = pt == 0 ? 1 : (pt == 1 ? 4 : 16);
          if (n > 0) { ATT_LOADBLK(dil0, r, n - 1); ATT_STOREBLK((n - 1) & 1); } else { ATT_ZEROBLK(1); }
          ATT_LOADBLK(dil0, r, n); ATT_STOREBLK(n & 1);
          const size_t q0row = (size_t)(b * 2048 + dil0 * (128 * n + 16 * w + fr) + r);
#pragma unroll
          for (int ks = 0; ks < 4; ++ks) qn[ks] = *(const bf16x8*)(Q + q0row * 2048 + hd * 128 + 32 * ks + 8 * fq); }
        for (int i = I0; i < I1; ++i) {
            int pt, r, n; ATT_UNIT(i, pt, r, n);
            const int dil = pt == 0 ? 1 : (pt == 1 ? 4 : 16);
            bf16* Op = (bf16*)(F.ws + (pt == 0 ? WS_O1 : WS_O2));
            const int qi = 16 * w + fr; const size_t qrow = (size_t)(b * 2048 + dil * (128 * n + qi) + r);
            bf16x8 qf[4];
#pragma unroll
            for (int ks = 0; ks < 4; ++ks) qf[ks] = qn[ks];
            int npt = 0, nr = 0, nn = 0;
            if (i + 1 < I1) { ATT_UNIT(i + 1, npt, nr, nn); const int ndil = npt == 0 ? 1 : (npt == 1 ? 4 : 16); ATT_LOADBLK(ndil, nr, nn);
                const size_t nqrow = (size_t)(b * 2048 + ndil * (128 * nn + qi) + nr);
#pragma unroll
                for (int ks = 0; ks < 4; ++ks) qn[ks] = *(const bf16x8*)(Q + nqrow * 2048 + hd * 128 + 32 * ks + 8 * fq); }
            __syncthreads();
            const int sprev = (n + 1) & 1, scur = n & 1;
            f32x4 s[9];
#pragma unroll
            for (int kbi = 0; kbi < 9; ++kbi) { s[kbi] = (f32x4){0.f, 0.f, 0.f, 0.f}; const int kb = w + kbi;
                if (n > 0 || kb >= 8) { const LAS unsigned char* kt = F.lds + (kb < 8 ? sprev : scur) * SLOT + (16 * (kb & 7) + fr) * ATT_PITCH + fq * 16;
                    bf16x8 ka[4];
#pragma unroll
                    for (int ks = 0; ks < 4; ++ks) ka[ks] = *(const LAS bf16x8*)(kt + ks * 64);
#pragma unroll
                    for (int ks = 0; ks < 4; ++ks) s[kbi] = __builtin_amdgcn_mfma_f32_16x16x32_bf16(ka[ks], qf[ks], s[kbi], 0, 0, 0); } }
            float mx = -1.0e30f;
#pragma unroll
            for (int kbi = 0; kbi < 9; ++kbi) { const bool blk = (n > 0) || (w + kbi >= 8);
#pragma unroll
                for (int rg = 0; rg < 4; ++rg) { const bool ok = blk && (kbi == 0 ? (4 * fq + rg >= fr) : (kbi == 8 ? (4 * fq + rg <= fr) : true));
                    s[kbi][rg] = ok ? s[kbi][rg] : -1.0e30f; mx = fmaxf(mx, s[kbi][rg]); } }
            mx = fmaxf(mx, __shfl_xor(mx, 16)); mx = fmaxf(mx, __shfl_xor(mx, 32));
            float lsum = 0.f;
#pragma unroll
            for (int kbi = 0; kbi < 9; ++kbi)
#pragma unroll
                for (int rg = 0; rg < 4; ++rg) { const float pvv = __builtin_amdgcn_exp2f(s[kbi][rg] - mx); s[kbi][rg] = pvv; lsum += pvv; }
            lsum += __shfl_xor(lsum, 16); lsum += __shfl_xor(lsum, 32);
            f32x4 o[8];
#pragma unroll
            for (int db = 0; db < 8; ++db) o[db] = (f32x4){0.f, 0.f, 0.f, 0.f};
            const int trow = 4 * fq + ((lane & 15) >> 2), tcol = (lane & 3) * 8;
#pragma unroll
            for (int kk = 0; kk < 5; ++kk) { const int kba = w + 2 * kk, kbb = (kk < 4) ? kba + 1 : kba;
                if (n > 0 || kbb >= 8 || kba >= 8) {
                    v4u pw; pw.x = pk2(s[2 * kk][0], s[2 * kk][1]); pw.y = pk2(s[2 * kk][2], s[2 * kk][3]);
                    if (kk < 4) { pw.z = pk2(s[2 * kk + 1][0], s[2 * kk + 1][1]); pw.w = pk2(s[2 * kk + 1][2], s[2 * kk + 1][3]); } else { pw.z = 0u; pw.w = 0u; }
                    const bf16x8 pf = __builtin_bit_cast(bf16x8, pw);
                    const LAS unsigned char* va = F.lds + ATT_VOFF + (kba < 8 ? sprev : scur) * SLOT + (16 * (kba & 7) + trow) * ATT_PITCH + tcol;
                    const LAS unsigned char* vb = F.lds + ATT_VOFF + (kbb < 8 ? sprev : scur) * SLOT + (16 * (kbb & 7) + trow) * ATT_PITCH + tcol;
                    s16x4 lo[8], hi[8];
#pragma unroll
                    for (int db = 0; db < 8; ++db) { lo[db] = __builtin_amdgcn_ds_read_tr16_b64_v4i16((LAS s16x4*)(va + 32 * db)); hi[db] = __builtin_amdgcn_ds_read_tr16_b64_v4i16((LAS s16x4*)(vb + 32 * db)); }
#pragma unroll
                    for (int db = 0; db < 8; ++db) { const bf16x8 vf = __builtin_shufflevector(lo[db], hi[db], 0, 1, 2, 3, 4, 5, 6, 7); o[db] = __builtin_amdgcn_mfma_f32_16x16x32_bf16(vf, pf, o[db], 0, 0, 0); } } }
            const float inv = 1.0f / lsum;
            if (!FUSE) {
#pragma unroll
                for (int db = 0; db < 8; ++db) { v2u wv; wv.x = pk2(o[db][0] * inv, o[db][1] * inv); wv.y = pk2(o[db][2] * inv, o[db][3] * inv); *(v2u*)(Op + qrow * 2048 + hd * 128 + 16 * db + 4 * fq) = wv; }
                if (fq == 0) LSE[((size_t)pt * M + qrow) * 16 + hd] = mx + __builtin_amdgcn_logf(lsum);
            } else {
                const float l3 = mx + __builtin_amdgcn_logf(lsum), l1 = LSE[((size_t)0 * M + qrow) * 16 + hd], l2 = LSE[((size_t)1 * M + qrow) * 16 + hd];
                const float mm = fmaxf(l1, fmaxf(l2, l3)); const float w1r = __builtin_amdgcn_exp2f(l1 - mm), w2r = __builtin_amdgcn_exp2f(l2 - mm), w3r = __builtin_amdgcn_exp2f(l3 - mm); const float iw = 1.0f / (w1r + w2r + w3r);
                const float w1 = w1r * iw, w2 = w2r * iw, w3 = w3r * iw * inv;
                const bf16* O1 = (const bf16*)(F.ws + WS_O1); const bf16* O2 = (const bf16*)(F.ws + WS_O2); bf16* A2 = (bf16*)(F.ws + WS_A2H);
#pragma unroll
                for (int db = 0; db < 8; ++db) { const size_t oo = qrow * 2048 + hd * 128 + 16 * db + 4 * fq; const v2u a = *(const v2u*)(O1 + oo), c = *(const v2u*)(O2 + oo);
                    v2u wv; wv.x = pk2(w1 * bflo(a.x) + w2 * bflo(c.x) + w3 * o[db][0], w1 * bfhi(a.x) + w2 * bfhi(c.x) + w3 * o[db][1]); wv.y = pk2(w1 * bflo(a.y) + w2 * bflo(c.y) + w3 * o[db][2], w1 * bfhi(a.y) + w2 * bfhi(c.y) + w3 * o[db][3]);
                    *(v2u*)(A2 + qrow * 4096 + 2048 + hd * 128 + 16 * db + 4 * fq) = wv; }
            }
            __syncthreads();
            if (i + 1 < I1) { ATT_STOREBLK(nn & 1); if (nn == 0) { ATT_ZEROBLK(1); } }
        }
#undef ATT_UNIT
#undef ATT_LOADBLK
#undef ATT_STOREBLK
#undef ATT_ZEROBLK
    }
    __syncthreads();
}
constexpr int SP_WPITCH = 272, SP_VPITCH = 288, SP_VOFF = 128 * SP_WPITCH;
__device__ __forceinline__ void spatial_mfma(Frame& F, const float* wsp, const float* bsp, const float* ln_g, const float* ln_b) {
    const bf16* UV = (const bf16*)(F.ws + WS_UV); bf16* A2 = (bf16*)(F.ws + WS_A2S); const float* VST = (const float*)(F.ws + WS_VSTAT);
    LAS unsigned char* Wt = F.lds; LAS unsigned char* Vt = F.lds + SP_VOFF; LAS float* muS = (LAS float*)(F.lds + SP_VOFF + 128 * SP_VPITCH);
    LAS float* rsS = muS + 256; LAS unsigned char* Ut = F.lds + SP_VOFF + 128 * SP_VPITCH + 2048;
    const int w = F.wave, lane = F.lane, fr = lane & 15, fq = lane >> 4, tid = F.tid;
    const int trow = 4 * fq + ((lane & 15) >> 2), tcol = (lane & 3) * 8;
    const int nun = (8 * 16 * 8 - (int)blockIdx.x + F.G - 1) / F.G;
    if (nun <= 0) return;
    int gcur = -1;
    v4u pvA[4], pvB[4]; v4u puA[4], puB[4]; f32x4 pgA[4], pgB[4]; f32x4 st[8];
#define SP_PREFETCH(it_, PV_, PU_, PG_) do { const int u_ = (int)blockIdx.x + ((it_) >> 2) * F.G, g_ = u_ & 7, dq_ = (it_) & 3; const size_t r0_ = (size_t)(u_ >> 3) * 128; \
        _Pragma("unroll") for (int j = 0; j < 4; ++j) { const int c = tid + 512 * j, sr = c >> 4, ch = c & 15; PV_[j] = *(const v4u*)(UV + (r0_ + sr) * UV_LD + 4096 + g_ * 512 + dq_ * 128 + ch * 8); } \
        { const int dc = g_ * 512 + dq_ * 128 + (tid & 15) * 8; PG_[0] = *(const f32x4*)(ln_g + dc); PG_[1] = *(const f32x4*)(ln_g + dc + 4); PG_[2] = *(const f32x4*)(ln_b + dc); PG_[3] = *(const f32x4*)(ln_b + dc + 4); } \
        _Pragma("unroll") for (int j = 0; j < 4; ++j) { const int c = tid + 512 * j, sr = c >> 4, ch = c & 15; PU_[j] = *(const v4u*)(UV + (r0_ + sr) * UV_LD + g_ * 512 + dq_ * 128 + ch * 8); } } while (0)
#define SP_STATLOAD(un_) do { const int u_ = (int)blockIdx.x + (un_) * F.G; const f32x4* sp = (const f32x4*)(VST + ((size_t)(u_ >> 3) * 128 + (tid >> 2)) * 128) + (tid & 3) * 8; \
        _Pragma("unroll") for (int j = 0; j < 8; ++j) st[j] = sp[j]; } while (0)
#define SP_STATFIN(buf_) do { float s1 = 0.f, s2 = 0.f; _Pragma("unroll") for (int j = 0; j < 8; ++j) { s1 += st[j][0] + st[j][2]; s2 += st[j][1] + st[j][3]; } \
        s1 += __shfl_xor(s1, 1); s1 += __shfl_xor(s1, 2); s2 += __shfl_xor(s2, 1); s2 += __shfl_xor(s2, 2); \
        if ((tid & 3) == 0) { const float mu = s1 * (1.0f / 4096.0f), var = fmaxf(s2 * (1.0f / 4096.0f) - mu * mu, 0.f); muS[(buf_) * 128 + (tid >> 2)] = mu; rsS[(buf_) * 128 + (tid >> 2)] = rsqrtf(var + NORM_EPS); } } while (0)
    const int nit = nun * 4;
    __syncthreads();
    SP_STATLOAD(0); SP_STATFIN(0); SP_PREFETCH(0, pvA, puA, pgA); if (nit > 1) SP_PREFETCH(1, pvB, puB, pgB);
    float bias[8];
#define SP_ITER(it, PV_, PU_, PG_) do { \
        const int ui = (it) >> 2, dq = (it) & 3, u = (int)blockIdx.x + ui * F.G, g = u & 7; const size_t row0 = (size_t)(u >> 3) * 128; \
        __syncthreads(); \
        if (g != gcur) { gcur = g; \
            for (int e = tid; e < 128 * 16; e += NWAVES * 64) { const int t = e >> 4, ch = e & 15; const f32x4 a = *(const f32x4*)(wsp + (size_t)g * 16384 + t * 128 + ch * 8), c = *(const f32x4*)(wsp + (size_t)g * 16384 + t * 128 + ch * 8 + 4); \
                const int s0 = ch * 8; v4u o; o.x = pk2(s0 + 0 <= t ? a[0] : 0.f, s0 + 1 <= t ? a[1] : 0.f); o.y = pk2(s0 + 2 <= t ? a[2] : 0.f, s0 + 3 <= t ? a[3] : 0.f); \
                o.z = pk2(s0 + 4 <= t ? c[0] : 0.f, s0 + 5 <= t ? c[1] : 0.f); o.w = pk2(s0 + 6 <= t ? c[2] : 0.f, s0 + 7 <= t ? c[3] : 0.f); \
                *(LAS v4u*)(Wt + t * SP_WPITCH + ch * 16) = o; } \
            _Pragma("unroll") for (int tb = 0; tb < 8; ++tb) bias[tb] = bsp[g * 128 + 16 * tb + fr]; } \
        const int sb = ui & 1; \
        _Pragma("unroll") for (int j = 0; j < 4; ++j) { const int c = tid + 512 * j, sr = c >> 4, ch = c & 15; const v4u v = PV_[j]; const float mu = muS[sb * 128 + sr], rs = rsS[sb * 128 + sr]; \
            v4u o; o.x = pk2((bflo(v.x) - mu) * rs * PG_[0][0] + PG_[2][0], (bfhi(v.x) - mu) * rs * PG_[0][1] + PG_[2][1]); o.y = pk2((bflo(v.y) - mu) * rs * PG_[0][2] + PG_[2][2], (bfhi(v.y) - mu) * rs * PG_[0][3] + PG_[2][3]); \
            o.z = pk2((bflo(v.z) - mu) * rs * PG_[1][0] + PG_[3][0], (bfhi(v.z) - mu) * rs * PG_[1][1] + PG_[3][1]); o.w = pk2((bflo(v.w) - mu) * rs * PG_[1][2] + PG_[3][2], (bfhi(v.w) - mu) * rs * PG_[1][3] + PG_[3][3]); \
            *(LAS v4u*)(Vt + sr * SP_VPITCH + ch * 16) = o; } \
        _Pragma("unroll") for (int j = 0; j < 4; ++j) { const int c = tid + 512 * j, sr = c >> 4, ch = c & 15; *(LAS v4u*)(Ut + sr * SP_VPITCH + ch * 16) = PU_[j]; } \
        const bool newunit = (dq == 3) && (ui + 1 < nun); \
        if (newunit) SP_STATLOAD(ui + 1); \
        if ((it) + 2 < nit) SP_PREFETCH((it) + 2, PV_, PU_, PG_); \
        __syncthreads(); \
        bf16x8 vf[4]; \
        _Pragma("unroll") for (int ks = 0; ks < 4; ++ks) { const s16x4 lo = __builtin_amdgcn_ds_read_tr16_b64_v4i16((LAS s16x4*)(Vt + (32 * ks + trow) * SP_VPITCH + 32 * w + tcol)); const s16x4 hi = __builtin_amdgcn_ds_read_tr16_b64_v4i16((LAS s16x4*)(Vt + (32 * ks + 16 + trow) * SP_VPITCH + 32 * w + tcol)); \
            vf[ks] = __builtin_shufflevector(lo, hi, 0, 1, 2, 3, 4, 5, 6, 7); } \
        _Pragma("unroll") for (int tb = 0; tb < 8; ++tb) { f32x4 acc = (f32x4){0.f, 0.f, 0.f, 0.f}; \
            _Pragma("unroll") for (int ks = 0; ks < 4; ++ks) if (ks <= tb / 2) { const LAS unsigned char* wp = Wt + (16 * tb + fr) * SP_WPITCH + (32 * ks + 4 * fq) * 2; const v2u lo = *(const LAS v2u*)wp, hi = *(const LAS v2u*)(wp + 32); \
                const bf16x8 wf = __builtin_bit_cast(bf16x8, (v4u){lo.x, lo.y, hi.x, hi.y}); acc = __builtin_amdgcn_mfma_f32_16x16x32_bf16(vf[ks], wf, acc, 0, 0, 0); } \
            LAS v2u* up = (LAS v2u*)(Ut + (16 * tb + fr) * SP_VPITCH + (16 * w + 4 * fq) * 2); const v2u uu = *up; \
            const float bb = bias[tb]; v2u o; o.x = pk2(bflo(uu.x) * (acc[0] + bb), bfhi(uu.x) * (acc[1] + bb)); o.y = pk2(bflo(uu.y) * (acc[2] + bb), bfhi(uu.y) * (acc[3] + bb)); \
            *up = o; } \
        if (newunit) SP_STATFIN((ui + 1) & 1); \
        __syncthreads(); \
        _Pragma("unroll") for (int j = 0; j < 4; ++j) { const int c = tid + 512 * j, sr = c >> 4, ch = c & 15; *(v4u*)(A2 + (row0 + sr) * 4096 + g * 512 + dq * 128 + ch * 8) = *(const LAS v4u*)(Ut + sr * SP_VPITCH + ch * 16); } } while (0)
    for (int it2 = 0; it2 < nit; it2 += 2) { SP_ITER(it2, pvA, puA, pgA); if (it2 + 1 < nit) SP_ITER(it2 + 1, pvB, puB, pgB); }
#undef SP_ITER
#undef SP_PREFETCH
#undef SP_STATLOAD
#undef SP_STATFIN
    __syncthreads();
}
template <int NN_> struct StaticOrderT { int G, c;
    __device__ __forceinline__ bool next(int i, pg8::Unit& u) const { constexpr int nM = M / 256, nN = NN_, nwg = nM * nN, NX = pg8::NXCD, WG = pg8::WGM; static_assert(nwg % NX == 0 && nM % WG == 0, "whole groups");
        const int L = i * G + c; if (L >= nwg) return false; const int wgid = (L % NX) * (nwg / NX) + L / NX; constexpr int nig = WG * nN; const int gid = wgid / nig, rem = wgid % nig; u.pm = gid * WG + rem % WG; u.pn = rem / WG; return true; }
    __device__ __forceinline__ void a_ready(const pg8::Unit&) const {}
    __device__ __forceinline__ void done(const pg8::Unit&) const {} };
template <class Epi, int NN_> __device__ __forceinline__ void run_gemm(Frame& F, const void* A, const void* Bt, int Kk, const Epi& E) {
    pg8::Gemm g{(const pg8::bf16_t*)A, (const pg8::bf16_t*)Bt, M, NN_ * 256, Kk}; StaticOrderT<NN_> S; S.G = F.G; S.c = (int)blockIdx.x;
    pg8::gemm_phase<Epi, StaticOrderT<NN_>, true, true>(F.lds + RING_OFF, g, S, E); }
struct Args { const float* in[25]; float* out; unsigned char* ws; int ph_lo, ph_hi, li, pad; };
__global__ void __launch_bounds__(NWAVES * 64, 2) trunk_fwd(Args args) {
    extern __shared__ __attribute__((aligned(16))) unsigned char lds[];
    Frame F;
    F.lds = (LAS unsigned char*)lds;
    F.MISC = (volatile LAS unsigned*)(F.lds + MISC_OFF);
    F.tid = threadIdx.x; F.lane = F.tid & 63; F.wave = __builtin_amdgcn_readfirstlane(F.tid >> 6);
    F.G = gridDim.x; { const int bx = blockIdx.x; F.vcu = (F.G % 8 == 0) ? (bx % 8) * (F.G / 8) + bx / 8 : bx; }
    F.ws = args.ws; F.ctl = (gu32*)(args.ws + WS_CTL);
    for (int u = F.tid; u < (LDS_BYTES - LDSCTL_OFF) / 4; u += NWAVES * 64) ((LAS unsigned*)(F.lds + LDSCTL_OFF))[u] = 0u;
    __syncthreads();
    XcdBarrier bar; bar.bar = (unsigned*)(F.ctl + CW_BAR); bar.x = 0; bar.st = nullptr;
    if (N_LAUNCHES == 1) bar = xcd_barrier_post((unsigned*)(F.ctl + CW_BAR), F.MISC + 8);
    const int lo = args.ph_lo, hi = args.ph_hi;
#define IN(k) (lo <= (k) && (k) < hi)
#define SEAM(k) do { if (IN(k) && IN((k) + 1)) xcd_barrier(bar); } while (0)
    const float* const* in = args.in;
    unsigned char* ws = args.ws;
    float* SHIFT = (float*)(ws + WS_MODV); float* APRE = SHIFT + MODV_N; float* APOST = APRE + MODV_N;
    bf16* Hb = (bf16*)(ws + WS_H); bf16* Fb = (bf16*)(ws + WS_F); bf16* HID = (bf16*)(ws + WS_HID);
    const float* x_in = in[0]; float* xo = args.out; bf16* XB = (bf16*)(ws + WS_XB);
#define MV(l, sub) ((size_t)((l) * 3 + (sub)) * 8 * 2048)
    typedef pg8::StaticOrder SO;
#define GEMM_PHASE(EPI, Aptr, Bptr, Nn, Kk, Eobj) run_gemm<EPI, (Nn) / 256>(F, (Aptr), (Bptr), (Kk), (Eobj))
#define FFN_PHASES(P, f) \
    if (IN(P)) { pg8::EpiSwiGLU E_{HID, FF}; GEMM_PHASE(pg8::EpiSwiGLU, Hb, ws + WS_WGU + (size_t)(f) * WGU_SZ, 2 * FF, D, E_); } SEAM(P); \
    if (IN((P) + 1)) { pg8::EpiPlain E_{Fb, D}; GEMM_PHASE(pg8::EpiPlain, HID, ws + WS_WDN + (size_t)(f) * WDN_SZ, D, FF, E_); } SEAM((P) + 1);

    if (IN(0)) p0_prologue(F, in);
    SEAM(0);
    if (IN(1)) rowpass<false, true, false, false>(F, x_in, nullptr, nullptr, nullptr, APRE + MV(0, 0), SHIFT + MV(0, 0), Hb);
    SEAM(1);
    FFN_PHASES(2, 0)
    if (IN(4)) rowpass<true, true, false, true>(F, x_in, XB, Fb, APOST + MV(0, 0), APRE + MV(0, 1), SHIFT + MV(0, 1), Hb);
    SEAM(4);
    if (IN(5)) { pg8::EpiHyb E_{ws + WS_BIG, (const int*)in[2], QSCALE};
        GEMM_PHASE(pg8::EpiHyb, Hb, ws + WS_WHIN, HYB_N - 256, D, E_); dt_minigemm(F, Hb, (const bf16*)(ws + WS_WHIN) + (size_t)44 * 256 * 2048, (float*)(ws + WS_DT)); }
    SEAM(5);
    if (IN(6)) { ssd_prepass(F, in); attn_phase_mfma<0, 16, false>(F); }
    SEAM(6);
    if (IN(7)) { for (int u = blockIdx.x; u < 256; u += F.G) ssd_unit_mfma(F, u >> 5, u & 31, in); attn_phase_mfma<16, 24, true>(F); }
    SEAM(7);
    if (IN(8)) {
        LAS float* rsT = (LAS float*)(F.lds + RING_BYTES); const float* SSQ = (const float*)(ws + WS_SSQ);
        { const int nN_ = D / 256, nwg_ = (M / 256) * nN_;
          for (int i = 0; i < 16; ++i) { const int L_ = i * F.G + (int)blockIdx.x; if (L_ >= nwg_) break; const int wg_ = (L_ % 8) * (nwg_ / 8) + L_ / 8; const int pm_ = (wg_ / (8 * nN_)) * 8 + (wg_ % (8 * nN_)) % 8;
            if (F.tid < 256) { const f32x4* sp = (const f32x4*)(SSQ + (size_t)(pm_ * 256 + F.tid) * 32); float sm = 0.f;
#pragma unroll
              for (int j = 0; j < 8; ++j) { const f32x4 q = sp[j]; sm += (q[0] + q[1]) + (q[2] + q[3]); }
              rsT[i * 256 + F.tid] = rsqrtf(sm * (1.0f / 2048.0f) + NORM_EPS); } } }
        __syncthreads();
        pg8::EpiPlainMid E_{Fb, D, rsT}; GEMM_PHASE(pg8::EpiPlainMid, ws + WS_A2H, ws + WS_WHOUT, D, 4096, E_); }
    SEAM(8);
    if (IN(9)) rowpass<true, true, true, true>(F, XB, XB, Fb, APOST + MV(0, 1), APRE + MV(0, 2), SHIFT + MV(0, 2), Hb);
    SEAM(9);
    FFN_PHASES(10, 1)
    if (IN(12)) rowpass<true, true, true, true>(F, XB, XB, Fb, APOST + MV(0, 2), APRE + MV(1, 0), SHIFT + MV(1, 0), Hb);
    SEAM(12);
    FFN_PHASES(13, 2)
    if (IN(15)) rowpass<true, true, true, true>(F, XB, XB, Fb, APOST + MV(1, 0), APRE + MV(1, 1), SHIFT + MV(1, 1), Hb);
    SEAM(15);
    if (IN(16)) { pg8::EpiGelu E_{(bf16*)(ws + WS_UV), UV_LD, in[19], (float*)(ws + WS_VSTAT), 16}; GEMM_PHASE(pg8::EpiGelu, Hb, ws + WS_WSIN, 8192, D, E_); }
    SEAM(16);
    if (IN(17)) spatial_mfma(F, in[22], in[23], in[20], in[21]);
    SEAM(17);
    if (IN(18)) { pg8::EpiPlain E_{Fb, D}; GEMM_PHASE(pg8::EpiPlain, ws + WS_A2S, ws + WS_WSOUT, D, 4096, E_); }
    SEAM(18);
    if (IN(19)) rowpass<true, true, true, true>(F, XB, XB, Fb, APOST + MV(1, 1), APRE + MV(1, 2), SHIFT + MV(1, 2), Hb);
    SEAM(19);
    FFN_PHASES(20, 3)
    if (IN(22)) rowpass<true, false, true, false>(F, XB, xo, Fb, APOST + MV(1, 2), nullptr, nullptr, nullptr);
#undef IN
#undef SEAM
}

extern "C" void kernel_launch(void* const* d_in, const int* in_sizes, int n_in, void* d_out, int out_size, void* d_ws, size_t ws_size, hipStream_t stream) {
    static int grid = 0;
    if (grid == 0) {
        if (n_in != 25 || in_sizes[0] != M * D || out_size != M * D || ws_size < WS_END) { fprintf(stderr, "kernel_launch: unexpected shapes (n_in %d, in0 %d, out %d, ws %zu < %zu); nothing launched\n", n_in, n_in > 0 ? in_sizes[0] : -1, out_size, ws_size, (size_t)WS_END); grid = -1; return; }
        int dev = 0, cus = 0, per_cu = 0;
        if (hipGetDevice(&dev) != hipSuccess || hipDeviceGetAttribute(&cus, hipDeviceAttributeMultiprocessorCount, dev) != hipSuccess) { grid = -1; return; }
        if (hipFuncSetAttribute((const void*)trunk_fwd, hipFuncAttributeMaxDynamicSharedMemorySize, LDS_BYTES) != hipSuccess) { fprintf(stderr, "kernel_launch: hipFuncSetAttribute failed\n"); grid = -1; return; }
        if (hipOccupancyMaxActiveBlocksPerMultiprocessor(&per_cu, (const void*)trunk_fwd, NWAVES * 64, LDS_BYTES) != hipSuccess || per_cu < 1) { fprintf(stderr, "kernel_launch: occupancy query reports %d blocks per CU\n", per_cu); }
        (void)hipGetLastError();
        grid = cus;
    }
    if (grid < 0) return;
    if (hipMemsetAsync((char*)d_ws + WS_CTL, 0, CTL_ZERO_BYTES, stream) != hipSuccess) return;
    Args a{};
    for (int i = 0; i < 25; ++i) a.in[i] = (const float*)d_in[i];
    a.out = (float*)d_out; a.ws = (unsigned char*)d_ws; a.pad = 0;
    for (int li = 0; li < N_LAUNCHES; ++li) {
        a.ph_lo = (N_LAUNCHES == 1) ? 0 : li; a.ph_hi = (N_LAUNCHES == 1) ? NPHASE : li + 1; a.li = li;
        hipLaunchKernelGGL(trunk_fwd, dim3(grid), dim3(NWAVES * 64), LDS_BYTES, stream, a);
    }
}
```

Baseline: 6.469 ms.

## Defer weight transposes into barrier waits and prefetch across several kernels

Most fp32-to-bf16 weight transposes move out of the prologue and into the grid-barrier seams. Waves other than the barrier thread do deferred transpose items while thread 0 spins, and static asserts check that each weight is ready before its first use. The change also prefetches rows one ahead in rowpass, stages the dt weights in LDS for a two-accumulator mini-GEMM, and hoists the Z and O1/O2 loads in SSD and attention. It further replaces __syncthreads with an lgkmcnt-plus-s_barrier wait that skips vmcnt. These changes add register pressure and a hard-coded dependency schedule that only applies with 256 blocks.

```diff
diff --git a/kernel.hip b/kernel.hip
--- a/kernel.hip
+++ b/kernel.hip
@@ -339,6 +339,7 @@
 #define RLX_AGENT __ATOMIC_RELAXED, __HIP_MEMORY_SCOPE_AGENT
 #define LDS_WAIT() asm volatile("s_waitcnt lgkmcnt(0)" ::: "memory")
 #define VM_WAIT() asm volatile("s_waitcnt vmcnt(0)" ::: "memory")
+#define WG_SYNC_LDS() asm volatile("s_waitcnt lgkmcnt(0)\n\ts_barrier" ::: "memory")
 __device__ __forceinline__ float bf2f(unsigned short b) { return __uint_as_float(((unsigned)b) << 16); }
 __device__ __forceinline__ float bflo(unsigned w) { return __uint_as_float(w << 16); }
 __device__ __forceinline__ float bfhi(unsigned w) { return __uint_as_float(w & 0xffff0000u); }
@@ -424,6 +425,35 @@
     __syncthreads();
 }
 
+template <class Hook> __device__ __forceinline__ void xcd_barrier_h(const XcdBarrier& b, const Hook& hook) {
+    asm volatile("s_waitcnt vmcnt(0)" ::: "memory");
+    __syncthreads();
+    if (threadIdx.x == 0) {
+        unsigned* bar = b.bar;
+        __builtin_amdgcn_s_waitcnt(0);
+        unsigned nloc = b.st[0], nx = b.st[1];
+        if (nloc == 0u) { xcd_barrier_complete(bar, b.x, nloc, nx); b.st[0] = nloc; b.st[1] = nx; }
+        const unsigned old = xb_add(&bar[XB_XSUB(b.x)], 1u);
+        const unsigned gen = old / nloc;
+        if (old + 1u == (gen + 1u) * nloc) {
+            __builtin_amdgcn_fence(__ATOMIC_RELEASE, "agent");
+            asm volatile("s_waitcnt vmcnt(0)" ::: "memory");
+            const unsigned og = xb_add(&bar[XB_TOP], 1u);
+            const unsigned tg = og / nx;
+            if (og + 1u == (tg + 1u) * nx) xb_add(&bar[XB_TOPGEN], 1u);
+            else XB_SPIN(xb_ld(&bar[XB_TOPGEN]) == tg, bar);
+            __builtin_amdgcn_fence(__ATOMIC_ACQUIRE, "agent");
+            xb_add(&bar[XB_XGEN(b.x)], 1u);
+            asm volatile("s_waitcnt vmcnt(0)" ::: "memory");
+        } else {
+            XB_SPIN(xb_ld(&bar[XB_XGEN(b.x)]) == gen, bar);
+            __builtin_amdgcn_fence(__ATOMIC_ACQUIRE, "agent");
+            asm volatile("s_waitcnt vmcnt(0)" ::: "memory");
+        }
+    } else hook();
+    WG_SYNC_LDS();
+}
+
 struct Frame {
     LAS unsigned char* lds;
     volatile LAS unsigned* MISC;
@@ -462,6 +492,16 @@
         *(GAS v4u*)(WT + (size_t)drow * K + k0 + 8 * c) = o; }
     LDS_WAIT(); asm volatile("" ::: "memory");
 }
+constexpr int I_F = 32 * 88, I_HIN = 32 * 176, I_DT = 32, I_O = 64 * 32, I_SIN = 32 * 128;
+constexpr int NITEMS = 12 * I_F + I_HIN + I_DT + I_O + I_SIN + I_O;
+constexpr int DEF_SEAMS = 20, DEF_PER_SEAM = 256 * 7, DEF_N = DEF_SEAMS * DEF_PER_SEAM, DEF_HIN0 = 3328;
+constexpr int DEF_P_HOUT = I_HIN - DEF_HIN0, DEF_P_F12 = DEF_P_HOUT + I_O, DEF_P_SIN = DEF_P_F12 + 6 * I_F, DEF_P_SOUT = DEF_P_SIN + I_SIN, DEF_P_F3 = DEF_P_SOUT + I_O;
+static_assert(DEF_P_F3 + 3 * I_F == DEF_N, "deferred list fills the barriers exactly");
+constexpr int def_last_seam(int end_pos) { return (end_pos - 1) / DEF_PER_SEAM; }
+static_assert(def_last_seam(DEF_P_HOUT) + 2 <= 5 && def_last_seam(DEF_P_F12) + 2 <= 8 && def_last_seam(DEF_P_F12 + 2 * I_F) + 2 <= 10 && def_last_seam(DEF_P_F12 + 3 * I_F) + 2 <= 11 &&
+              def_last_seam(DEF_P_F12 + 5 * I_F) + 2 <= 13 && def_last_seam(DEF_P_SIN) + 2 <= 14 && def_last_seam(DEF_P_SOUT) + 2 <= 16 && def_last_seam(DEF_P_F3) + 2 <= 18 &&
+              def_last_seam(DEF_P_F3 + 2 * I_F) + 2 <= 20 && def_last_seam(DEF_N) + 2 <= 21, "every deferred weight is visible by the phase that first reads it");
+__device__ __forceinline__ bool defer_on(const Frame& F) { return N_LAUNCHES == 1 && F.G == 256; }
 __device__ __forceinline__ int hyb_in_row(int n0) {
     if (n0 < 5120) return n0;
     if (n0 < 5152) return 44 * 256;
@@ -503,25 +543,39 @@
         __syncthreads();
         LAS float* scr = (LAS float*)(F.lds + F.wave * 16640);
         const int gw = F.vcu * NWAVES + F.wave, NGW = F.G * NWAVES;
-        constexpr int I_F = 32 * 88, I_HIN = 32 * 176, I_DT = 32, I_O = 64 * 32, I_SIN = 32 * 128;
-        constexpr int NITEMS = 12 * I_F + I_HIN + I_DT + I_O + I_SIN + I_O;
+        const bool defer = defer_on(F);
         for (int it = gw; it < NITEMS; it += NGW) {
             int r = NITEMS - 1 - it;
             if (r < 12 * I_F) {
+                if (defer && r >= 3 * I_F) continue;
                 const int f = r / (3 * I_F), which = (r / I_F) % 3, q = r % I_F;
                 if (which < 2) { const int kb = q / 88, n0 = (q % 88) * 64; const float* W = (which == 0 ? in[7] : in[8]) + (size_t)f * 2048 * 5632; const int dr = (n0 >> 7) * 256 + which * 128 + (n0 & 127);
                     transpose_item64(W, 5632, 2048, (bf16*)(F.ws + WS_WGU + f * WGU_SZ), kb * 64, n0, dr, dr + 32, scr, F.lane); }
                 else { const int kb = q / 32, n0 = (q % 32) * 64; transpose_item64(in[9] + (size_t)f * 5632 * 2048, 2048, 5632, (bf16*)(F.ws + WS_WDN + f * WDN_SZ), kb * 64, n0, n0, n0 + 32, scr, F.lane); }
                 continue; }
             r -= 12 * I_F;
-            if (r < I_HIN) { const int kb = r / 176, p_ = r % 176, n0 = p_ < 80 ? 64 * p_ : 5152 + 64 * (p_ - 80);
+            if (r < I_HIN) { if (defer && r >= DEF_HIN0) continue; const int kb = r / 176, p_ = r % 176, n0 = p_ < 80 ? 64 * p_ : 5152 + 64 * (p_ - 80);
                 transpose_item64(in[10], 11296, 2048, (bf16*)(F.ws + WS_WHIN), kb * 64, n0, hyb_in_row(n0), hyb_in_row(n0 + 32), scr, F.lane); continue; } r -= I_HIN;
             if (r < I_DT) { transpose_item(in[10], 11296, 2048, (bf16*)(F.ws + WS_WHIN), r * 64, 5120, hyb_in_row(5120), scr, F.lane); continue; } r -= I_DT;
-            if (r < I_O) { const int kb = r / 32, n0 = (r % 32) * 64; transpose_item64(in[17], 2048, 4096, (bf16*)(F.ws + WS_WHOUT), kb * 64, n0, n0, n0 + 32, scr, F.lane, kb < 32 ? in[16] : nullptr); continue; } r -= I_O;
-            if (r < I_SIN) { const int kb = r / 128, n0 = (r % 128) * 64; transpose_item64(in[18], 8192, 2048, (bf16*)(F.ws + WS_WSIN), kb * 64, n0, n0, n0 + 32, scr, F.lane); continue; } r -= I_SIN;
-            { const int kb = r / 32, n0 = (r % 32) * 64; transpose_item64(in[24], 2048, 4096, (bf16*)(F.ws + WS_WSOUT), kb * 64, n0, n0, n0 + 32, scr, F.lane); }
-        }
-    }
+            if (r < I_O) { if (defer) continue; const int kb = r / 32, n0 = (r % 32) * 64; transpose_item64(in[17], 2048, 4096, (bf16*)(F.ws + WS_WHOUT), kb * 64, n0, n0, n0 + 32, scr, F.lane, kb < 32 ? in[16] : nullptr); continue; } r -= I_O;
+            if (r < I_SIN) { if (defer) continue; const int kb = r / 128, n0 = (r % 128) * 64; transpose_item64(in[18], 8192, 2048, (bf16*)(F.ws + WS_WSIN), kb * 64, n0, n0, n0 + 32, scr, F.lane); continue; } r -= I_SIN;
+            { if (defer) continue; const int kb = r / 32, n0 = (r % 32) * 64; transpose_item64(in[24], 2048, 4096, (bf16*)(F.ws + WS_WSOUT), kb * 64, n0, n0, n0 + 32, scr, F.lane); }
+        }
+    }
+}
+
+__device__ __forceinline__ void deferred_item(Frame& F, const float* const* in, int dx) {
+    LAS float* scr = (LAS float*)(F.lds + F.wave * 16640);
+    const float* W; bf16* WT; const float* ks = nullptr; int N, K, kb, n0, drA, drB;
+    if (dx < DEF_P_HOUT) { const int p = DEF_HIN0 + dx, p_ = p % 176; kb = p / 176; n0 = p_ < 80 ? 64 * p_ : 5152 + 64 * (p_ - 80); W = in[10]; N = 11296; K = 2048; WT = (bf16*)(F.ws + WS_WHIN); drA = hyb_in_row(n0); drB = hyb_in_row(n0 + 32); }
+    else if (dx < DEF_P_F12) { const int i = dx - DEF_P_HOUT; kb = i / 32; n0 = (i % 32) * 64; W = in[17]; N = 2048; K = 4096; WT = (bf16*)(F.ws + WS_WHOUT); drA = n0; drB = n0 + 32; ks = kb < 32 ? in[16] : nullptr; }
+    else if (dx >= DEF_P_SIN && dx < DEF_P_SOUT) { const int i = dx - DEF_P_SIN; kb = i / 128; n0 = (i % 128) * 64; W = in[18]; N = 8192; K = 2048; WT = (bf16*)(F.ws + WS_WSIN); drA = n0; drB = n0 + 32; }
+    else if (dx >= DEF_P_SOUT && dx < DEF_P_F3) { const int i = dx - DEF_P_SOUT; kb = i / 32; n0 = (i % 32) * 64; W = in[24]; N = 2048; K = 4096; WT = (bf16*)(F.ws + WS_WSOUT); drA = n0; drB = n0 + 32; }
+    else { const int r = dx < DEF_P_SIN ? 3 * I_F + (dx - DEF_P_F12) : 9 * I_F + (dx - DEF_P_F3), f = r / (3 * I_F), which = (r / I_F) % 3, q = r % I_F;
+        if (which < 2) { kb = q / 88; n0 = (q % 88) * 64; W = (which == 0 ? in[7] : in[8]) + (size_t)f * 2048 * 5632; N = 5632; K = 2048; WT = (bf16*)(F.ws + WS_WGU + f * WGU_SZ); drA = (n0 >> 7) * 256 + which * 128 + (n0 & 127); }
+        else { kb = q / 32; n0 = (q % 32) * 64; W = in[9] + (size_t)f * 5632 * 2048; N = 2048; K = 5632; WT = (bf16*)(F.ws + WS_WDN + f * WDN_SZ); drA = n0; }
+        drB = drA + 32; }
+    transpose_item64(W, N, K, WT, kb * 64, n0, drA, drB, scr, F.lane, ks);
 }
 
 template <bool HAS_F, bool HAS_H, bool XIN16, bool XOUT16>
@@ -534,16 +588,21 @@
         for (int j = 0; j < 8; ++j) { const int c = 4 * F.lane + 256 * j;
             if (HAS_F) ap[j] = *(const f32x4*)(apost + b * 2048 + c);
             if (HAS_H) { pr[j] = *(const f32x4*)(apre + b * 2048 + c); sh[j] = *(const f32x4*)(shift + b * 2048 + c); } }
+        v2u nx16[8], nf[8]; f32x4 nx32[8];
+#define RP_LOAD(rrow) do { const size_t r_ = (size_t)(r0 + (rrow)); _Pragma("unroll") for (int j = 0; j < 8; ++j) { const size_t o_ = r_ * D + 4 * F.lane + 256 * j; \
+            if (XIN16) nx16[j] = *(const v2u*)((const bf16*)xin_ + o_); else nx32[j] = *(const f32x4*)((const float*)xin_ + o_); \
+            if (HAS_F) nf[j] = *(const v2u*)(fbuf + o_); } } while (0)
+        RP_LOAD(0);
         for (int rr = 0; rr < 8; ++rr) {
             const size_t r = (size_t)(r0 + rr);
-            f32x4 xv[8];
-#pragma unroll
-            for (int j = 0; j < 8; ++j) { const size_t o = r * D + 4 * F.lane + 256 * j;
-                if (XIN16) { const v2u w = *(const v2u*)((const bf16*)xin_ + o); xv[j] = (f32x4){bflo(w.x), bfhi(w.x), bflo(w.y), bfhi(w.y)}; } else xv[j] = *(const f32x4*)((const float*)xin_ + o); }
+            f32x4 xv[8]; v2u fw[8];
+#pragma unroll
+            for (int j = 0; j < 8; ++j) { if (XIN16) { const v2u w = nx16[j]; xv[j] = (f32x4){bflo(w.x), bfhi(w.x), bflo(w.y), bfhi(w.y)}; } else xv[j] = nx32[j]; if (HAS_F) fw[j] = nf[j]; }
+            if (rr + 1 < 8) RP_LOAD(rr + 1);
             if (HAS_F) {
                 f32x4 fv[8]; float ss = 0.f;
 #pragma unroll
-                for (int j = 0; j < 8; ++j) { const v2u w = *(const v2u*)(fbuf + r * D + 4 * F.lane + 256 * j); fv[j] = (f32x4){bflo(w.x), bfhi(w.x), bflo(w.y), bfhi(w.y)};
+                for (int j = 0; j < 8; ++j) { const v2u w = fw[j]; fv[j] = (f32x4){bflo(w.x), bfhi(w.x), bflo(w.y), bfhi(w.y)};
                     ss += (fv[j][0] * fv[j][0] + fv[j][1] * fv[j][1]) + (fv[j][2] * fv[j][2] + fv[j][3] * fv[j][3]); }
                 const float rstd = rsqrtf(wave_sum(ss) * (1.0f / D) + NORM_EPS);
 #pragma unroll
@@ -562,16 +621,22 @@
     }
 }
 
+#undef RP_LOAD
 __device__ __forceinline__ void dt_minigemm(Frame& F, const bf16* Hb, const bf16* Wt, float* DT) {
-    const int gw = F.vcu * NWAVES + F.wave, fr = F.lane & 15, fq = F.lane >> 4;
-    for (int it = gw; it < M / 8; it += F.G * NWAVES) {
-        const int rb = it >> 1, ch = it & 1;
-        const bf16* ap = Hb + (size_t)(16 * rb + fr) * 2048 + 8 * fq; const bf16* bp = Wt + (size_t)(16 * ch + fr) * 2048 + 8 * fq;
-        f32x4 a0 = (f32x4){0.f, 0.f, 0.f, 0.f};
-#pragma unroll 16
-        for (int ks = 0; ks < 64; ++ks) { const bf16x8 av = *(const bf16x8*)(ap + 32 * ks), wv = *(const bf16x8*)(bp + 32 * ks); a0 = __builtin_amdgcn_mfma_f32_16x16x32_bf16(av, wv, a0, 0, 0, 0); }
-#pragma unroll
-        for (int rg = 0; rg < 4; ++rg) DT[(size_t)(16 * rb + 4 * fq + rg) * 32 + 16 * ch + fr] = a0[rg];
+    constexpr int WP = 4112;
+    __syncthreads();
+    for (int e = F.tid; e < 32 * 256; e += NWAVES * 64) { const int row = e >> 8, c16 = e & 255; *(LAS v4u*)(F.lds + row * WP + c16 * 16) = *(const v4u*)(Wt + (size_t)row * 2048 + c16 * 8); }
+    __syncthreads();
+    const int fr = F.lane & 15, fq = F.lane >> 4;
+    if (F.wave < 4)
+    for (int rb = F.vcu * 4 + F.wave; rb < M / 16; rb += F.G * 4) {
+        const bf16* ap = Hb + (size_t)(16 * rb + fr) * 2048 + 8 * fq; const LAS unsigned char* b0 = F.lds + fr * WP + fq * 16; const LAS unsigned char* b1 = b0 + 16 * WP;
+        f32x4 a0 = (f32x4){0.f, 0.f, 0.f, 0.f}, a1 = a0;
+#pragma unroll 8
+        for (int ks = 0; ks < 64; ++ks) { const bf16x8 av = *(const bf16x8*)(ap + 32 * ks), w0 = *(const LAS bf16x8*)(b0 + 64 * ks), w1 = *(const LAS bf16x8*)(b1 + 64 * ks);
+            a0 = __builtin_amdgcn_mfma_f32_16x16x32_bf16(av, w0, a0, 0, 0, 0); a1 = __builtin_amdgcn_mfma_f32_16x16x32_bf16(av, w1, a1, 0, 0, 0); }
+#pragma unroll
+        for (int rg = 0; rg < 4; ++rg) { DT[(size_t)(16 * rb + 4 * fq + rg) * 32 + fr] = a0[rg]; DT[(size_t)(16 * rb + 4 * fq + rg) * 32 + 16 + fr] = a1[rg]; }
     }
 }
 
@@ -649,13 +714,18 @@
 #pragma unroll
     for (int i = 0; i < 4; ++i) S[i] = (f32x4){0.f, 0.f, 0.f, 0.f};
     v4u pfb[4], pfc[4], pfx[2]; float pdt[2], pacs[2], pacsL = 0.f, pdtl = 0.f, pacsl = 0.f;
+    const unsigned vo_bc = (unsigned)((tid >> 4) * 3072 + (tid & 15) * 8) * 2u, vo_x = (unsigned)((tid >> 3) * 3072 + (tid & 7) * 8) * 2u, vo_d = (unsigned)((tid >> 3) * 32) * 4u, vo_t = (unsigned)(tid * 32) * 4u;
 #define SSD_LOAD(c) do { const size_t row0_ = (size_t)b * 2048 + (size_t)(c) * 128; \
-        _Pragma("unroll") for (int j = 0; j < 4; ++j) { const int cc = tid + 512 * j, l = cc >> 4, ch = cc & 15; pfb[j] = *(const v4u*)(XC + (row0_ + l) * 3072 + 2048 + g * 128 + ch * 8); pfc[j] = *(const v4u*)(XC + (row0_ + l) * 3072 + 2560 + g * 128 + ch * 8); } \
-        _Pragma("unroll") for (int j = 0; j < 2; ++j) { const int cc = tid + 512 * j, l = cc >> 3, ch = cc & 7; pfx[j] = *(const v4u*)(XC + (row0_ + l) * 3072 + h * 64 + ch * 8); pdt[j] = DTS[(row0_ + l) * 32 + h]; pacs[j] = ACS[(row0_ + l) * 32 + h]; } \
-        pacsL = ACS[(row0_ + 127) * 32 + h]; if (tid < 128) { pdtl = DTS[(row0_ + tid) * 32 + h]; pacsl = ACS[(row0_ + tid) * 32 + h]; } } while (0)
-    SSD_LOAD(0);
+        const unsigned char* xb_ = (const unsigned char*)(XC + row0_ * 3072 + 2048 + g * 128); const unsigned char* xx_ = (const unsigned char*)(XC + row0_ * 3072 + h * 64); \
+        const unsigned char* db_ = (const unsigned char*)(DTS + row0_ * 32 + h); const unsigned char* ab_ = (const unsigned char*)(ACS + row0_ * 32 + h); \
+        _Pragma("unroll") for (int j = 0; j < 4; ++j) { pfb[j] = *(const v4u*)(xb_ + (size_t)j * (32 * 3072 * 2) + vo_bc); pfc[j] = *(const v4u*)(xb_ + (size_t)j * (32 * 3072 * 2) + 1024 + vo_bc); } \
+        _Pragma("unroll") for (int j = 0; j < 2; ++j) { pfx[j] = *(const v4u*)(xx_ + (size_t)j * (64 * 3072 * 2) + vo_x); pdt[j] = *(const float*)(db_ + (size_t)j * (64 * 32 * 4) + vo_d); pacs[j] = *(const float*)(ab_ + (size_t)j * (64 * 32 * 4) + vo_d); } \
+        pacsL = *(const float*)(ab_ + 127 * 32 * 4); if (tid < 128) { pdtl = *(const float*)(db_ + vo_t); pacsl = *(const float*)(ab_ + vo_t); } } while (0)
+    const unsigned vo_z = (unsigned)((16 * w + fr) * 2048 + 4 * fq) * 2u; v2u zv[4];
+#define SSD_ZLOAD(c) do { const unsigned char* zb_ = (const unsigned char*)(Z + ((size_t)b * 2048 + (size_t)(c) * 128) * 2048 + h * 64); _Pragma("unroll") for (int pb = 0; pb < 4; ++pb) zv[pb] = *(const v2u*)(zb_ + vo_z + 32 * pb); } while (0)
+    SSD_LOAD(0); SSD_ZLOAD(0);
     for (int c = 0; c < 16; ++c) {
-        __syncthreads();
+        WG_SYNC_LDS();
 #pragma unroll
         for (int i = 0; i < 4; ++i) { const int nb = 4 * (w & 1) + i, pb = w >> 1; v2u sv; sv.x = pk2(S[i][0], S[i][1]); sv.y = pk2(S[i][2], S[i][3]); *(LAS v2u*)(ST + (16 * nb + fr) * SS_XP + (16 * pb + 4 * fq) * 2) = sv; }
 #pragma unroll
@@ -666,12 +736,8 @@
             *(LAS v4u*)(Xw + l * SS_XP + ch * 16) = xw; }
         if (tid < 128) { acsS[tid] = pacsl; dtS[tid] = pdtl; }
         const float eL = __expf(pacsL);
-        __syncthreads();
-        const int l = 16 * w + fr; const size_t zrow = ((size_t)b * 2048 + (size_t)c * 128 + l) * 2048 + h * 64 + 4 * fq;
-        v2u zv[4];
-#pragma unroll
-        for (int pb = 0; pb < 4; ++pb) zv[pb] = *(const v2u*)(Z + zrow + 16 * pb);
-        asm volatile("" ::: "memory");
+        WG_SYNC_LDS();
+        const int l = 16 * w + fr;
         if (c + 1 < 16) SSD_LOAD(c + 1);
         bf16x8 cf[4];
 #pragma unroll
@@ -693,32 +759,39 @@
 #pragma unroll
         for (int kk = 0; kk < 4; ++kk) if (2 * kk <= w) {
             const int sa = 32 * kk, hasb = (2 * kk + 1 <= w), sb = hasb ? sa + 16 : sa;
+            int lz = 0; asm volatile("" : "+v"(lz));
+            const LAS unsigned char* Bz = Bm + lz; const LAS unsigned char* Xz = Xr + lz;
+            bf16x8 fa[4], fb[4], xf[4];
+#pragma unroll
+            for (int ks = 0; ks < 4; ++ks) { fa[ks] = ld_perm(Bz + (sa + fr) * SS_BP + (32 * ks + 4 * fq) * 2); fb[ks] = ld_perm(Bz + (sb + fr) * SS_BP + (32 * ks + 4 * fq) * 2); }
             f32x4 ga = (f32x4){0.f, 0.f, 0.f, 0.f}, gb = ga;
 #pragma unroll
-            for (int ks = 0; ks < 4; ++ks) { const bf16x8 fa = ld_perm(Bm + (sa + fr) * SS_BP + (32 * ks + 4 * fq) * 2); ga = __builtin_amdgcn_mfma_f32_16x16x32_bf16(fa, cf[ks], ga, 0, 0, 0);
-                if (hasb) { const bf16x8 fb = ld_perm(Bm + (sb + fr) * SS_BP + (32 * ks + 4 * fq) * 2); gb = __builtin_amdgcn_mfma_f32_16x16x32_bf16(fb, cf[ks], gb, 0, 0, 0); } }
+            for (int ks = 0; ks < 4; ++ks) { ga = __builtin_amdgcn_mfma_f32_16x16x32_bf16(fa[ks], cf[ks], ga, 0, 0, 0); gb = __builtin_amdgcn_mfma_f32_16x16x32_bf16(fb[ks], cf[ks], gb, 0, 0, 0); }
             const f32x4 aa = *(const LAS f32x4*)(acsS + sa + 4 * fq), da = *(const LAS f32x4*)(dtS + sa + 4 * fq), ab = *(const LAS f32x4*)(acsS + sb + 4 * fq), db = *(const LAS f32x4*)(dtS + sb + 4 * fq);
+#pragma unroll
+            for (int pb = 0; pb < 4; ++pb) { const s16x4 lo = __builtin_amdgcn_ds_read_tr16_b64_v4i16((LAS s16x4*)(Xz + (sa + trow) * SS_XP + 32 * pb + tcol)); const s16x4 hi = __builtin_amdgcn_ds_read_tr16_b64_v4i16((LAS s16x4*)(Xz + (sb + trow) * SS_XP + 32 * pb + tcol));
+                xf[pb] = __builtin_shufflevector(lo, hi, 0, 1, 2, 3, 4, 5, 6, 7); }
 #pragma unroll
             for (int rg = 0; rg < 4; ++rg) { const int s1 = sa + 4 * fq + rg, s2 = sa + 16 + 4 * fq + rg;
                 ga[rg] = (s1 <= l) ? ga[rg] * __expf(acs_l - aa[rg]) * da[rg] : 0.f; gb[rg] = (hasb && s2 <= l) ? gb[rg] * __expf(acs_l - ab[rg]) * db[rg] : 0.f; }
             v4u mw; mw.x = pk2(ga[0], ga[1]); mw.y = pk2(ga[2], ga[3]); mw.z = pk2(gb[0], gb[1]); mw.w = pk2(gb[2], gb[3]);
             const bf16x8 mf = __builtin_bit_cast(bf16x8, mw);
-            bf16x8 xf[4];
-#pragma unroll
-            for (int pb = 0; pb < 4; ++pb) { const s16x4 lo = __builtin_amdgcn_ds_read_tr16_b64_v4i16((LAS s16x4*)(Xr + (sa + trow) * SS_XP + 32 * pb + tcol)); const s16x4 hi = __builtin_amdgcn_ds_read_tr16_b64_v4i16((LAS s16x4*)(Xr + (sb + trow) * SS_XP + 32 * pb + tcol));
-                xf[pb] = __builtin_shufflevector(lo, hi, 0, 1, 2, 3, 4, 5, 6, 7); }
 #pragma unroll
             for (int pb = 0; pb < 4; ++pb) acc[pb] = __builtin_amdgcn_mfma_f32_16x16x32_bf16(xf[pb], mf, acc[pb], 0, 0, 0);
         }
         float ssq = 0.f; const size_t arow = ((size_t)b * 2048 + (size_t)c * 128 + l) * 4096 + h * 64 + 4 * fq;
-#pragma unroll
-        for (int pb = 0; pb < 4; ++pb) { const v2u xr = *(const LAS v2u*)(Xr + l * SS_XP + (16 * pb + 4 * fq) * 2);
+        v2u xrv[4];
+#pragma unroll
+        for (int pb = 0; pb < 4; ++pb) xrv[pb] = *(const LAS v2u*)(Xr + l * SS_XP + (16 * pb + 4 * fq) * 2);
+#pragma unroll
+        for (int pb = 0; pb < 4; ++pb) { const v2u xr = xrv[pb];
             const float y0 = (acc[pb][0] + bflo(xr.x) * dsk) * pg8::fast_silu(bflo(zv[pb].x)), y1 = (acc[pb][1] + bfhi(xr.x) * dsk) * pg8::fast_silu(bfhi(zv[pb].x));
             const float y2 = (acc[pb][2] + bflo(xr.y) * dsk) * pg8::fast_silu(bflo(zv[pb].y)), y3 = (acc[pb][3] + bfhi(xr.y) * dsk) * pg8::fast_silu(bfhi(zv[pb].y));
             ssq += (y0 * y0 + y1 * y1) + (y2 * y2 + y3 * y3);
             v2u o; o.x = pk2(y0, y1); o.y = pk2(y2, y3); *(v2u*)(A2 + arow + 16 * pb) = o; }
         ssq += __shfl_xor(ssq, 16); ssq += __shfl_xor(ssq, 32);
         if (fq == 0) SSQ[((size_t)b * 2048 + (size_t)c * 128 + l) * 32 + h] = ssq;
+        if (c + 1 < 16) SSD_ZLOAD(c + 1);
         f32x4 sacc[4];
 #pragma unroll
         for (int i = 0; i < 4; ++i) sacc[i] = (f32x4){0.f, 0.f, 0.f, 0.f};
@@ -734,6 +807,7 @@
         for (int i = 0; i < 4; ++i) S[i] = S[i] * eL + sacc[i];
     }
 #undef SSD_LOAD
+#undef SSD_ZLOAD
     __syncthreads();
 }
 constexpr int ATT_PITCH = 288;
@@ -770,17 +844,22 @@
                 const size_t nqrow = (size_t)(b * 2048 + ndil * (128 * nn + qi) + nr);
 #pragma unroll
                 for (int ks = 0; ks < 4; ++ks) qn[ks] = *(const bf16x8*)(Q + nqrow * 2048 + hd * 128 + 32 * ks + 8 * fq); }
-            __syncthreads();
+            WG_SYNC_LDS();
             const int sprev = (n + 1) & 1, scur = n & 1;
             f32x4 s[9];
-#pragma unroll
-            for (int kbi = 0; kbi < 9; ++kbi) { s[kbi] = (f32x4){0.f, 0.f, 0.f, 0.f}; const int kb = w + kbi;
-                if (n > 0 || kb >= 8) { const LAS unsigned char* kt = F.lds + (kb < 8 ? sprev : scur) * SLOT + (16 * (kb & 7) + fr) * ATT_PITCH + fq * 16;
-                    bf16x8 ka[4];
-#pragma unroll
-                    for (int ks = 0; ks < 4; ++ks) ka[ks] = *(const LAS bf16x8*)(kt + ks * 64);
-#pragma unroll
-                    for (int ks = 0; ks < 4; ++ks) s[kbi] = __builtin_amdgcn_mfma_f32_16x16x32_bf16(ka[ks], qf[ks], s[kbi], 0, 0, 0); } }
+#define ATT_QK(kbi_) do { const int kb = w + (kbi_); const LAS unsigned char* kt = F.lds + (kb < 8 ? sprev : scur) * SLOT + (16 * (kb & 7) + fr) * ATT_PITCH + fq * 16; bf16x8 ka[4]; \
+                _Pragma("unroll") for (int ks = 0; ks < 4; ++ks) ka[ks] = *(const LAS bf16x8*)(kt + ks * 64); \
+                _Pragma("unroll") for (int ks = 0; ks < 4; ++ks) s[kbi_] = __builtin_amdgcn_mfma_f32_16x16x32_bf16(ka[ks], qf[ks], s[kbi_], 0, 0, 0); } while (0)
+#pragma unroll
+            for (int kbi = 0; kbi < 9; ++kbi) s[kbi] = (f32x4){0.f, 0.f, 0.f, 0.f};
+            if (n > 0) {
+#pragma unroll
+                for (int kbi = 0; kbi < 9; ++kbi) ATT_QK(kbi);
+            } else {
+#pragma unroll
+                for (int kbi = 0; kbi < 9; ++kbi) if (w + kbi >= 8) ATT_QK(kbi);
+            }
+#undef ATT_QK
             float mx = -1.0e30f;
 #pragma unroll
             for (int kbi = 0; kbi < 9; ++kbi) { const bool blk = (n > 0) || (w + kbi >= 8);
@@ -794,39 +873,48 @@
 #pragma unroll
                 for (int rg = 0; rg < 4; ++rg) { const float pvv = __builtin_amdgcn_exp2f(s[kbi][rg] - mx); s[kbi][rg] = pvv; lsum += pvv; }
             lsum += __shfl_xor(lsum, 16); lsum += __shfl_xor(lsum, 32);
+            v2u oa[8], oc[8]; float l1 = 0.f, l2 = 0.f;
+            if (FUSE) { const bf16* O1 = (const bf16*)(F.ws + WS_O1); const bf16* O2 = (const bf16*)(F.ws + WS_O2);
+                l1 = LSE[((size_t)0 * M + qrow) * 16 + hd]; l2 = LSE[((size_t)1 * M + qrow) * 16 + hd];
+#pragma unroll
+                for (int db = 0; db < 8; ++db) { const size_t oo = qrow * 2048 + hd * 128 + 16 * db + 4 * fq; oa[db] = *(const v2u*)(O1 + oo); oc[db] = *(const v2u*)(O2 + oo); } }
             f32x4 o[8];
 #pragma unroll
             for (int db = 0; db < 8; ++db) o[db] = (f32x4){0.f, 0.f, 0.f, 0.f};
             const int trow = 4 * fq + ((lane & 15) >> 2), tcol = (lane & 3) * 8;
-#pragma unroll
-            for (int kk = 0; kk < 5; ++kk) { const int kba = w + 2 * kk, kbb = (kk < 4) ? kba + 1 : kba;
-                if (n > 0 || kbb >= 8 || kba >= 8) {
-                    v4u pw; pw.x = pk2(s[2 * kk][0], s[2 * kk][1]); pw.y = pk2(s[2 * kk][2], s[2 * kk][3]);
-                    if (kk < 4) { pw.z = pk2(s[2 * kk + 1][0], s[2 * kk + 1][1]); pw.w = pk2(s[2 * kk + 1][2], s[2 * kk + 1][3]); } else { pw.z = 0u; pw.w = 0u; }
-                    const bf16x8 pf = __builtin_bit_cast(bf16x8, pw);
-                    const LAS unsigned char* va = F.lds + ATT_VOFF + (kba < 8 ? sprev : scur) * SLOT + (16 * (kba & 7) + trow) * ATT_PITCH + tcol;
-                    const LAS unsigned char* vb = F.lds + ATT_VOFF + (kbb < 8 ? sprev : scur) * SLOT + (16 * (kbb & 7) + trow) * ATT_PITCH + tcol;
-                    s16x4 lo[8], hi[8];
-#pragma unroll
-                    for (int db = 0; db < 8; ++db) { lo[db] = __builtin_amdgcn_ds_read_tr16_b64_v4i16((LAS s16x4*)(va + 32 * db)); hi[db] = __builtin_amdgcn_ds_read_tr16_b64_v4i16((LAS s16x4*)(vb + 32 * db)); }
-#pragma unroll
-                    for (int db = 0; db < 8; ++db) { const bf16x8 vf = __builtin_shufflevector(lo[db], hi[db], 0, 1, 2, 3, 4, 5, 6, 7); o[db] = __builtin_amdgcn_mfma_f32_16x16x32_bf16(vf, pf, o[db], 0, 0, 0); } } }
+#define ATT_PV(kk_) do { const int kba = w + 2 * (kk_), kbb = ((kk_) < 4) ? kba + 1 : kba; \
+                v4u pw; pw.x = pk2(s[2 * (kk_)][0], s[2 * (kk_)][1]); pw.y = pk2(s[2 * (kk_)][2], s[2 * (kk_)][3]); \
+                if ((kk_) < 4) { pw.z = pk2(s[((kk_) < 4 ? 2 * (kk_) + 1 : 8)][0], s[((kk_) < 4 ? 2 * (kk_) + 1 : 8)][1]); pw.w = pk2(s[((kk_) < 4 ? 2 * (kk_) + 1 : 8)][2], s[((kk_) < 4 ? 2 * (kk_) + 1 : 8)][3]); } else { pw.z = 0u; pw.w = 0u; } \
+                const bf16x8 pf = __builtin_bit_cast(bf16x8, pw); \
+                const LAS unsigned char* va = F.lds + ATT_VOFF + (kba < 8 ? sprev : scur) * SLOT + (16 * (kba & 7) + trow) * ATT_PITCH + tcol; \
+                const LAS unsigned char* vb = F.lds + ATT_VOFF + (kbb < 8 ? sprev : scur) * SLOT + (16 * (kbb & 7) + trow) * ATT_PITCH + tcol; \
+                s16x4 lo[8], hi[8];                                                  \
+                _Pragma("unroll") for (int db = 0; db < 8; ++db) { lo[db] = __builtin_amdgcn_ds_read_tr16_b64_v4i16((LAS s16x4*)(va + 32 * db)); hi[db] = __builtin_amdgcn_ds_read_tr16_b64_v4i16((LAS s16x4*)(vb + 32 * db)); } \
+                _Pragma("unroll") for (int db = 0; db < 8; ++db) { const bf16x8 vf = __builtin_shufflevector(lo[db], hi[db], 0, 1, 2, 3, 4, 5, 6, 7); o[db] = __builtin_amdgcn_mfma_f32_16x16x32_bf16(vf, pf, o[db], 0, 0, 0); } } while (0)
+            if (n > 0) {
+#pragma unroll
+                for (int kk = 0; kk < 5; ++kk) ATT_PV(kk);
+            } else {
+#pragma unroll
+                for (int kk = 0; kk < 5; ++kk) { const int kba = w + 2 * kk, kbb = (kk < 4) ? kba + 1 : kba; if (kbb >= 8 || kba >= 8) ATT_PV(kk); }
+            }
+#undef ATT_PV
             const float inv = 1.0f / lsum;
             if (!FUSE) {
 #pragma unroll
                 for (int db = 0; db < 8; ++db) { v2u wv; wv.x = pk2(o[db][0] * inv, o[db][1] * inv); wv.y = pk2(o[db][2] * inv, o[db][3] * inv); *(v2u*)(Op + qrow * 2048 + hd * 128 + 16 * db + 4 * fq) = wv; }
                 if (fq == 0) LSE[((size_t)pt * M + qrow) * 16 + hd] = mx + __builtin_amdgcn_logf(lsum);
             } else {
-                const float l3 = mx + __builtin_amdgcn_logf(lsum), l1 = LSE[((size_t)0 * M + qrow) * 16 + hd], l2 = LSE[((size_t)1 * M + qrow) * 16 + hd];
+                const float l3 = mx + __builtin_amdgcn_logf(lsum);
                 const float mm = fmaxf(l1, fmaxf(l2, l3)); const float w1r = __builtin_amdgcn_exp2f(l1 - mm), w2r = __builtin_amdgcn_exp2f(l2 - mm), w3r = __builtin_amdgcn_exp2f(l3 - mm); const float iw = 1.0f / (w1r + w2r + w3r);
                 const float w1 = w1r * iw, w2 = w2r * iw, w3 = w3r * iw * inv;
-                const bf16* O1 = (const bf16*)(F.ws + WS_O1); const bf16* O2 = (const bf16*)(F.ws + WS_O2); bf16* A2 = (bf16*)(F.ws + WS_A2H);
-#pragma unroll
-                for (int db = 0; db < 8; ++db) { const size_t oo = qrow * 2048 + hd * 128 + 16 * db + 4 * fq; const v2u a = *(const v2u*)(O1 + oo), c = *(const v2u*)(O2 + oo);
+                bf16* A2 = (bf16*)(F.ws + WS_A2H);
+#pragma unroll
+                for (int db = 0; db < 8; ++db) { const v2u a = oa[db], c = oc[db];
                     v2u wv; wv.x = pk2(w1 * bflo(a.x) + w2 * bflo(c.x) + w3 * o[db][0], w1 * bfhi(a.x) + w2 * bfhi(c.x) + w3 * o[db][1]); wv.y = pk2(w1 * bflo(a.y) + w2 * bflo(c.y) + w3 * o[db][2], w1 * bfhi(a.y) + w2 * bfhi(c.y) + w3 * o[db][3]);
                     *(v2u*)(A2 + qrow * 4096 + 2048 + hd * 128 + 16 * db + 4 * fq) = wv; }
             }
-            __syncthreads();
+            WG_SYNC_LDS();
             if (i + 1 < I1) { ATT_STOREBLK(nn & 1); if (nn == 0) { ATT_ZEROBLK(1); } }
         }
 #undef ATT_UNIT
@@ -862,7 +950,7 @@
     float bias[8];
 #define SP_ITER(it, PV_, PU_, PG_) do { \
         const int ui = (it) >> 2, dq = (it) & 3, u = (int)blockIdx.x + ui * F.G, g = u & 7; const size_t row0 = (size_t)(u >> 3) * 128; \
-        __syncthreads(); \
+        WG_SYNC_LDS(); \
         if (g != gcur) { gcur = g; \
             for (int e = tid; e < 128 * 16; e += NWAVES * 64) { const int t = e >> 4, ch = e & 15; const f32x4 a = *(const f32x4*)(wsp + (size_t)g * 16384 + t * 128 + ch * 8), c = *(const f32x4*)(wsp + (size_t)g * 16384 + t * 128 + ch * 8 + 4); \
                 const int s0 = ch * 8; v4u o; o.x = pk2(s0 + 0 <= t ? a[0] : 0.f, s0 + 1 <= t ? a[1] : 0.f); o.y = pk2(s0 + 2 <= t ? a[2] : 0.f, s0 + 3 <= t ? a[3] : 0.f); \
@@ -878,7 +966,7 @@
         const bool newunit = (dq == 3) && (ui + 1 < nun); \
         if (newunit) SP_STATLOAD(ui + 1); \
         if ((it) + 2 < nit) SP_PREFETCH((it) + 2, PV_, PU_, PG_); \
-        __syncthreads(); \
+        WG_SYNC_LDS(); \
         bf16x8 vf[4]; \
         _Pragma("unroll") for (int ks = 0; ks < 4; ++ks) { const s16x4 lo = __builtin_amdgcn_ds_read_tr16_b64_v4i16((LAS s16x4*)(Vt + (32 * ks + trow) * SP_VPITCH + 32 * w + tcol)); const s16x4 hi = __builtin_amdgcn_ds_read_tr16_b64_v4i16((LAS s16x4*)(Vt + (32 * ks + 16 + trow) * SP_VPITCH + 32 * w + tcol)); \
             vf[ks] = __builtin_shufflevector(lo, hi, 0, 1, 2, 3, 4, 5, 6, 7); } \
@@ -889,7 +977,7 @@
             const float bb = bias[tb]; v2u o; o.x = pk2(bflo(uu.x) * (acc[0] + bb), bfhi(uu.x) * (acc[1] + bb)); o.y = pk2(bflo(uu.y) * (acc[2] + bb), bfhi(uu.y) * (acc[3] + bb)); \
             *up = o; } \
         if (newunit) SP_STATFIN((ui + 1) & 1); \
-        __syncthreads(); \
+        WG_SYNC_LDS(); \
         _Pragma("unroll") for (int j = 0; j < 4; ++j) { const int c = tid + 512 * j, sr = c >> 4, ch = c & 15; *(v4u*)(A2 + (row0 + sr) * 4096 + g * 512 + dq * 128 + ch * 8) = *(const LAS v4u*)(Ut + sr * SP_VPITCH + ch * 16); } } while (0)
     for (int it2 = 0; it2 < nit; it2 += 2) { SP_ITER(it2, pvA, puA, pgA); if (it2 + 1 < nit) SP_ITER(it2 + 1, pvB, puB, pgB); }
 #undef SP_ITER
@@ -921,8 +1009,9 @@
     if (N_LAUNCHES == 1) bar = xcd_barrier_post((unsigned*)(F.ctl + CW_BAR), F.MISC + 8);
     const int lo = args.ph_lo, hi = args.ph_hi;
 #define IN(k) (lo <= (k) && (k) < hi)
-#define SEAM(k) do { if (IN(k) && IN((k) + 1)) xcd_barrier(bar); } while (0)
+#define SEAM(k) do { if (IN(k) && IN((k) + 1)) { if ((k) < DEF_SEAMS) xcd_barrier_h(bar, [&]() { if (defer && F.wave >= 1) deferred_item(F, in, ((k) * 256 + F.vcu) * 7 + F.wave - 1); }); else xcd_barrier(bar); } } while (0)
     const float* const* in = args.in;
+    const bool defer = defer_on(F);
     unsigned char* ws = args.ws;
     float* SHIFT = (float*)(ws + WS_MODV); float* APRE = SHIFT + MODV_N; float* APOST = APRE + MODV_N;
     bf16* Hb = (bf16*)(ws + WS_H); bf16* Fb = (bf16*)(ws + WS_F); bf16* HID = (bf16*)(ws + WS_HID);
```

Measured after the change: 6.374 ms. About the same (-1.5%).
